# Kernel optimization log

Measured on AMD Instinct MI355X. Metric: run time of the kernel, lower is better.

## Reference

```python
"""Two layers of a parallel-branch hybrid decoder trunk (Griffin-style gated merge).

Input  x: (BATCH, SEQ, D_MODEL) float32 residual stream.
Output   : (BATCH, SEQ, D_MODEL) residual stream after DEPTH layers.

Each layer:
  h = RMSNorm(x)
  one combined projection h @ w_in -> columns for four causal mixers + four gate blocks
    A: S5 complex-diagonal SSM (32 groups x 16 ch, 64-dim state each), ZOH, associative scan, GELU+GLU
    B: multi-scale causal mean pooling (windows 2/4/8/16) minus token, per-group linear, per-channel scale
    C: Conformer conv module: GLU -> causal depthwise conv (31) -> LayerNorm -> swish
    D: chunked gMLP spatial gating: u * (W_s v + b), W_s lower-triangular 128x128 per head
  each branch -> D_MODEL via its own projection, merged by per-channel sigmoid gates, one output projection
  x = x + RMSNorm(mix)
  x = x + RMSNorm(squared-ReLU MLP(RMSNorm(x)))
"""
import math
import jax, jax.numpy as jnp
from jax import lax

D_MODEL = 2048
BATCH = 4
SEQ = 2048
DEPTH = 2

N_BRANCH = 4
W_BRANCH = D_MODEL // 4
W_SSM = W_BRANCH
W_POOL = W_BRANCH
W_CONV = W_BRANCH
W_GMLP = W_BRANCH
SSM_GROUP = 16
SSM_GROUPS = W_SSM // SSM_GROUP
SSM_STATE = 64
POOL_WINDOWS = (2, 4, 8, 16)
POOL_GROUPS = len(POOL_WINDOWS)
POOL_GW = W_POOL // POOL_GROUPS
CONV_WIDTH = 31
GMLP_CHUNK = 128
GMLP_HEADS = 4
GMLP_HD = W_GMLP // GMLP_HEADS
D_FF = 4 * D_MODEL
EPS = 1e-6

OFF_SSM = 0
OFF_POOL = OFF_SSM + W_SSM
OFF_CONV = OFF_POOL + W_POOL
OFF_GMLP = OFF_CONV + 2 * W_CONV
OFF_GATE = OFF_GMLP + 2 * W_GMLP
IN_COLS = OFF_GATE + N_BRANCH * D_MODEL


def rms_norm(x, g):
    xf = x.astype(jnp.float32)
    y = xf * lax.rsqrt(jnp.mean(xf * xf, axis=-1, keepdims=True) + EPS)
    return (y * g.astype(jnp.float32)).astype(x.dtype)


def layer_norm(x, g, b):
    xf = x.astype(jnp.float32)
    mu = jnp.mean(xf, axis=-1, keepdims=True)
    xc = xf - mu
    var = jnp.mean(xc * xc, axis=-1, keepdims=True)
    y = xc * lax.rsqrt(var + EPS)
    return (y * g.astype(jnp.float32) + b.astype(jnp.float32)).astype(x.dtype)


def s5_mixer(u, a_re, a_im, log_dt, b_re, b_im, c_re, c_im, d_skip, w_glu):
    nb, L, _ = u.shape
    uf = u.astype(jnp.float32)
    ug = uf.reshape(nb, L, SSM_GROUPS, SSM_GROUP)
    dt = jnp.exp(log_dt.astype(jnp.float32))[:, None]
    ar = a_re.astype(jnp.float32)
    ai = a_im.astype(jnp.float32)
    mag = jnp.exp(ar * dt)
    ang = ai * dt
    lr = mag * jnp.cos(ang)
    li = mag * jnp.sin(ang)
    den = ar * ar + ai * ai
    fr = ((lr - 1.0) * ar + li * ai) / den
    fi = (li * ar - (lr - 1.0) * ai) / den
    br = b_re.astype(jnp.float32)
    bi = b_im.astype(jnp.float32)
    bbr = fr[:, :, None] * br - fi[:, :, None] * bi
    bbi = fr[:, :, None] * bi + fi[:, :, None] * br
    bur = jnp.einsum('gnp,blgp->blgn', bbr, ug)
    bui = jnp.einsum('gnp,blgp->blgn', bbi, ug)
    lam_r = jnp.broadcast_to(lr, bur.shape)
    lam_i = jnp.broadcast_to(li, bur.shape)

    def combine(e1, e2):
        a1r, a1i, b1r, b1i = e1
        a2r, a2i, b2r, b2i = e2
        return (a1r * a2r - a1i * a2i,
                a1r * a2i + a1i * a2r,
                a2r * b1r - a2i * b1i + b2r,
                a2r * b1i + a2i * b1r + b2i)

    _, _, sr, si = lax.associative_scan(combine, (lam_r, lam_i, bur, bui), axis=1)
    y = (jnp.einsum('gpn,blgn->blgp', c_re.astype(jnp.float32), sr)
         - jnp.einsum('gpn,blgn->blgp', c_im.astype(jnp.float32), si))
    y = y.reshape(nb, L, W_SSM) + d_skip.astype(jnp.float32) * uf
    z = jax.nn.gelu(y)
    zg = z @ w_glu.astype(jnp.float32)
    out = zg[..., :W_SSM] * jax.nn.sigmoid(zg[..., W_SSM:])
    return out.astype(u.dtype)


def pool_mixer(u, w_pool, pool_scale):
    nb, L, _ = u.shape
    uf = u.astype(jnp.float32)
    cs = jnp.pad(jnp.cumsum(uf, axis=1), ((0, 0), (1, 0), (0, 0)))
    t = jnp.arange(L)
    outs = []
    for gi, w in enumerate(POOL_WINDOWS):
        c = cs[:, :, gi * POOL_GW:(gi + 1) * POOL_GW]
        upper = c[:, 1:]
        lower = jnp.pad(c[:, :L + 1 - w], ((0, 0), (w - 1, 0), (0, 0)))
        count = jnp.minimum(t + 1, w).astype(jnp.float32)[None, :, None]
        mean = (upper - lower) / count
        outs.append(mean - uf[:, :, gi * POOL_GW:(gi + 1) * POOL_GW])
    pooled = jnp.stack(outs, axis=2)
    mixed = jnp.einsum('blgc,gcd->blgd', pooled, w_pool.astype(jnp.float32))
    out = mixed.reshape(nb, L, W_POOL) * pool_scale.astype(jnp.float32)
    return out.astype(u.dtype)


def conv_mixer(val, gate, w_dw, b_dw, ln_g, ln_b):
    v = val * jax.nn.sigmoid(gate)
    kern = w_dw.astype(v.dtype).reshape(CONV_WIDTH, 1, W_CONV)
    y = lax.conv_general_dilated(v, kern, window_strides=(1,), padding=[(CONV_WIDTH - 1, 0)],
                                 dimension_numbers=('NWC', 'WIO', 'NWC'),
                                 feature_group_count=W_CONV)
    y = y + b_dw.astype(y.dtype)
    y = layer_norm(y, ln_g, ln_b)
    return jax.nn.silu(y)


def gmlp_mixer(u, v, ln_g, ln_b, w_s, b_s):
    nb, L, _ = u.shape
    u = jax.nn.gelu(u)
    v = layer_norm(jax.nn.gelu(v), ln_g, ln_b)
    nc = L // GMLP_CHUNK
    vc = v.reshape(nb, nc, GMLP_CHUNK, GMLP_HEADS, GMLP_HD)
    mask = jnp.tril(jnp.ones((GMLP_CHUNK, GMLP_CHUNK), dtype=bool))
    ws = jnp.where(mask[None], w_s, jnp.zeros_like(w_s))
    sv = jnp.einsum('hts,bcshd->bcthd', ws, vc) + jnp.transpose(b_s)[None, None, :, :, None]
    return u * sv.reshape(nb, L, W_GMLP).astype(u.dtype)


def setup_inputs(seed: int = 0) -> dict:
    key = jax.random.key(seed)
    ks = iter(jax.random.split(key, 40))

    def nrm(shape, scale):
        return jax.random.normal(next(ks), shape, jnp.float32) * scale

    def gain(shape):
        return 1.0 + nrm(shape, 0.02)

    G, N, P = SSM_GROUPS, SSM_STATE, SSM_GROUP
    x = jax.random.normal(next(ks), (BATCH, SEQ, D_MODEL), jnp.float32)
    a_re = -0.5 + nrm((DEPTH, G, N), 0.01)
    a_im = jnp.pi * jnp.arange(N, dtype=jnp.float32)[None, None, :] + nrm((DEPTH, G, N), 0.01)
    log_dt = jax.random.uniform(next(ks), (DEPTH, G), jnp.float32,
                                minval=math.log(1e-3), maxval=math.log(1e-1))
    return {
        'x': x,
        'g_pre_mix': gain((DEPTH, D_MODEL)),
        'w_in': nrm((DEPTH, D_MODEL, IN_COLS), D_MODEL ** -0.5),
        'ssm_a_re': a_re,
        'ssm_a_im': a_im,
        'ssm_log_dt': log_dt,
        'ssm_b_re': nrm((DEPTH, G, N, P), (2 * P) ** -0.5),
        'ssm_b_im': nrm((DEPTH, G, N, P), (2 * P) ** -0.5),
        'ssm_c_re': nrm((DEPTH, G, P, N), (2 * N) ** -0.5),
        'ssm_c_im': nrm((DEPTH, G, P, N), (2 * N) ** -0.5),
        'ssm_d': nrm((DEPTH, W_SSM), 1.0),
        'ssm_w_glu': nrm((DEPTH, W_SSM, 2 * W_SSM), W_SSM ** -0.5),
        'pool_w': nrm((DEPTH, POOL_GROUPS, POOL_GW, POOL_GW), POOL_GW ** -0.5),
        'pool_scale': gain((DEPTH, W_POOL)),
        'conv_w': nrm((DEPTH, CONV_WIDTH, W_CONV), CONV_WIDTH ** -0.5),
        'conv_b': nrm((DEPTH, W_CONV), 0.02),
        'conv_ln_g': gain((DEPTH, W_CONV)),
        'conv_ln_b': nrm((DEPTH, W_CONV), 0.02),
        'gmlp_ln_g': gain((DEPTH, W_GMLP)),
        'gmlp_ln_b': nrm((DEPTH, W_GMLP), 0.02),
        'gmlp_ws': nrm((DEPTH, GMLP_HEADS, GMLP_CHUNK, GMLP_CHUNK), GMLP_CHUNK ** -0.5),
        'gmlp_bs': gain((DEPTH, GMLP_HEADS, GMLP_CHUNK)),
        'w_branch': nrm((DEPTH, N_BRANCH, W_BRANCH, D_MODEL), W_BRANCH ** -0.5),
        'w_o': nrm((DEPTH, D_MODEL, D_MODEL), D_MODEL ** -0.5),
        'g_post_mix': gain((DEPTH, D_MODEL)),
        'g_pre_mlp': gain((DEPTH, D_MODEL)),
        'w_ff1': nrm((DEPTH, D_MODEL, D_FF), D_MODEL ** -0.5),
        'w_ff2': nrm((DEPTH, D_FF, D_MODEL), D_FF ** -0.5),
        'g_post_mlp': gain((DEPTH, D_MODEL)),
    }


def reference(x, g_pre_mix, w_in, ssm_a_re, ssm_a_im, ssm_log_dt, ssm_b_re, ssm_b_im,
              ssm_c_re, ssm_c_im, ssm_d, ssm_w_glu, pool_w, pool_scale, conv_w, conv_b,
              conv_ln_g, conv_ln_b, gmlp_ln_g, gmlp_ln_b, gmlp_ws, gmlp_bs, w_branch, w_o,
              g_post_mix, g_pre_mlp, w_ff1, w_ff2, g_post_mlp):
    nb, L, _ = x.shape
    for l in range(DEPTH):
        h = rms_norm(x, g_pre_mix[l])
        proj = h @ w_in[l]
        y_ssm = s5_mixer(proj[..., OFF_SSM:OFF_SSM + W_SSM], ssm_a_re[l], ssm_a_im[l],
                         ssm_log_dt[l], ssm_b_re[l], ssm_b_im[l], ssm_c_re[l], ssm_c_im[l],
                         ssm_d[l], ssm_w_glu[l])
        y_pool = pool_mixer(proj[..., OFF_POOL:OFF_POOL + W_POOL], pool_w[l], pool_scale[l])
        y_conv = conv_mixer(proj[..., OFF_CONV:OFF_CONV + W_CONV],
                            proj[..., OFF_CONV + W_CONV:OFF_GMLP],
                            conv_w[l], conv_b[l], conv_ln_g[l], conv_ln_b[l])
        y_gmlp = gmlp_mixer(proj[..., OFF_GMLP:OFF_GMLP + W_GMLP],
                            proj[..., OFF_GMLP + W_GMLP:OFF_GATE],
                            gmlp_ln_g[l], gmlp_ln_b[l], gmlp_ws[l], gmlp_bs[l])
        ys = jnp.stack([y_ssm, y_pool, y_conv, y_gmlp], axis=2)
        yb = jnp.einsum('blkc,kcd->blkd', ys, w_branch[l])
        gates = jax.nn.sigmoid(
            proj[..., OFF_GATE:].reshape(nb, L, N_BRANCH, D_MODEL).astype(jnp.float32))
        merged = jnp.sum(yb.astype(jnp.float32) * gates, axis=2).astype(x.dtype)
        mix = merged @ w_o[l]
        x = x + rms_norm(mix, g_post_mix[l])
        h2 = rms_norm(x, g_pre_mlp[l])
        f = jnp.square(jax.nn.relu(h2 @ w_ff1[l])) @ w_ff2[l]
        x = x + rms_norm(f, g_post_mlp[l])
    return x
```

## Files before the change

### kernel.hip

```cpp
#include <hip/hip_runtime.h>
#include <hip/hip_cooperative_groups.h>
#include <cstdio>
#include <cstdint>
namespace cg = cooperative_groups;

namespace pg8 {
#define PG8_LAS __attribute__((address_space(3)))
typedef unsigned short bf16_t;
typedef short bf16x8 __attribute__((ext_vector_type(8)));
typedef float f32x4 __attribute__((ext_vector_type(4)));
typedef unsigned u32x4 __attribute__((ext_vector_type(4)));
typedef unsigned u32x2 __attribute__((ext_vector_type(2)));
constexpr int BM = 256, BK = 64, HALF = 128, HTB = HALF * BK * 2  , STAGE_BYTES = 8 * HTB, NXCD = 8, WGM = 8;

__host__ __device__ __forceinline__ int lds_byte(int r, int c) { const int st = (r >> 4) * 2 + (c >> 5), rr = r & 15, cc = c & 31, ob = rr * 64 + cc * 2; return st * 1024 + (ob ^ (((ob >> 9) & 1) << 5)); }
__host__ __device__ __forceinline__ void stage_rc(int b, int& R, int& C) { const int st = b / 1024, sb = b % 1024, swz = sb ^ (((sb >> 9) & 1) << 5); R = (st >> 1) * 16 + swz / 64; C = (st & 1) * 32 + (swz % 64) / 2; }
__host__ __device__ __forceinline__ int perm32(int rho) { const int n = rho >> 4, i = rho & 15; return 8 * (i >> 2) + 4 * n + (i & 3); }

struct Unit { int pm, pn, seg; };
struct Gemm { const bf16_t* A; const bf16_t* Bt; int M, N, K, lda, ldb, a_pn_off; };

struct StaticOrder {
    int nM, nN, nwg, G, c, reps;
    __host__ __device__ void init(int M, int N, int G_, int c_) { nM = M / BM; nN = N / BM; nwg = nM * nN; G = G_; c = c_; reps = 1; }
    __host__ __device__ bool next(int i, Unit& u) const {
        if (c < 0 || c >= nwg) return false; { const int nc = (nwg - c + G - 1) / G; if (i >= reps * nc) return false; i = i % nc; }
        const long L = (long)i * G + c;
        int wgid = (int)L; { const int q = nwg / NXCD, r = nwg % NXCD, xcd = wgid % NXCD, off = wgid / NXCD; wgid = (xcd < r ? xcd * (q + 1) : r * (q + 1) + (xcd - r) * q) + off; }
        const int nig = WGM * nN, gid = wgid / nig, fm = gid * WGM, gsz = (nM - fm) < WGM ? (nM - fm) : WGM;
        u.pm = fm + ((wgid % nig) % gsz); u.pn = (wgid % nig) / gsz; u.seg = 0; return true;
    }
    __device__ __forceinline__ void a_ready(const Unit&) const {}
    __device__ __forceinline__ void done(const Unit&) const {}
};
struct SegOrder : StaticOrder {
    __host__ __device__ bool next(int i, Unit& u) const { if (!StaticOrder::next(i >> 2, u)) return false; u.seg = i & 3; return true; }
};

__device__ __forceinline__ unsigned cvt_pk_bf16(float lo, float hi) { unsigned r; asm volatile("v_cvt_pk_bf16_f32 %0, %1, %2" : "=v"(r) : "v"(lo), "v"(hi)); return r; }
__device__ __forceinline__ float bf_lo(unsigned w) { return __uint_as_float(w << 16); }
__device__ __forceinline__ float bf_hi(unsigned w) { return __uint_as_float(w & 0xffff0000u); }
__device__ __forceinline__ float sigm(float x) { return __builtin_amdgcn_rcpf(1.0f + __expf(-x)); }

struct EpiF32 {
    static constexpr bool PERM = false, AFTER_DRAIN = false, KHOOK = false;
    float* C; int ldc;
    __device__ __forceinline__ void operator()(f32x4 (&acc)[2][2][4][2], const Unit& u, int wr, int wc, int fr, int fq) const {
        const int row0 = u.pm * BM + wr * 64 + fr, col0 = u.pn * BM + wc * 32 + 4 * fq;
#pragma unroll
        for (int ai = 0; ai < 2; ++ai)
#pragma unroll
            for (int m = 0; m < 4; ++m) { float* rowp = C + (size_t)(row0 + ai * HALF + m * 16) * ldc + col0;
#pragma unroll
                for (int bj = 0; bj < 2; ++bj)
#pragma unroll
                    for (int n = 0; n < 2; ++n) *(f32x4*)(rowp + bj * HALF + n * 16) = acc[ai][bj][m][n]; }
    }
};
template <int ACT> struct EpiBf16 {
    static constexpr bool PERM = true, AFTER_DRAIN = false, KHOOK = false;
    bf16_t* O; int ldc; bf16_t* O2; int ldc2; const float* scale; int coff;
    __device__ __forceinline__ void operator()(f32x4 (&acc)[2][2][4][2], const Unit& u, int wr, int wc, int fr, int fq) const {
        const int row0 = u.pm * BM + wr * 64 + fr; int colt = u.pn * BM; bf16_t* base = O; int ld = ldc; bool sg = false;
        if (ACT == 0 && u.pn >= 12) { base = O2; ld = ldc2; colt -= 12 * BM; sg = true; }
        const int col0 = colt + wc * 32 + 8 * fq + (ACT == 2 ? coff : 0), scol0 = u.pn * BM + wc * 32 + 8 * fq;
#pragma unroll
        for (int ai = 0; ai < 2; ++ai)
#pragma unroll
            for (int m = 0; m < 4; ++m) { bf16_t* rowp = base + (size_t)(row0 + ai * HALF + m * 16) * ld + col0;
#pragma unroll
                for (int bj = 0; bj < 2; ++bj) { f32x4 v0 = acc[ai][bj][m][0], v1 = acc[ai][bj][m][1];
                    if (ACT == 0) { if (sg) {
#pragma unroll
                        for (int j = 0; j < 4; ++j) { v0[j] = sigm(fmaxf(v0[j], -30.f)); v1[j] = sigm(fmaxf(v1[j], -30.f)); } } }
                    if (ACT == 1) {
#pragma unroll
                        for (int j = 0; j < 4; ++j) { const float a = fmaxf(v0[j], 0.f), b = fmaxf(v1[j], 0.f); v0[j] = a * a; v1[j] = b * b; } }
                    if (ACT == 2) { const f32x4 s0 = *(const f32x4*)(scale + scol0 + bj * HALF), s1 = *(const f32x4*)(scale + scol0 + bj * HALF + 4); v0 = v0 * s0; v1 = v1 * s1; }
                    u32x4 w; w.x = cvt_pk_bf16(v0[0], v0[1]); w.y = cvt_pk_bf16(v0[2], v0[3]); w.z = cvt_pk_bf16(v1[0], v1[1]); w.w = cvt_pk_bf16(v1[2], v1[3]);
                    *(u32x4*)(rowp + bj * HALF) = w; } }
    }
};
struct EpiGlu {
    static constexpr bool PERM = true, AFTER_DRAIN = false, KHOOK = false;
    bf16_t* O; int ldc;
    __device__ __forceinline__ void operator()(f32x4 (&acc)[2][2][4][2], const Unit& u, int wr, int wc, int fr, int fq) const {
        const int row0 = u.pm * BM + wr * 64 + fr, col0 = u.pn * HALF + wc * 32 + 8 * fq;
#pragma unroll
        for (int ai = 0; ai < 2; ++ai)
#pragma unroll
            for (int m = 0; m < 4; ++m) { bf16_t* rowp = O + (size_t)(row0 + ai * HALF + m * 16) * ldc + col0;
                f32x4 v0 = acc[ai][0][m][0], v1 = acc[ai][0][m][1]; const f32x4 g0 = acc[ai][1][m][0], g1 = acc[ai][1][m][1];
#pragma unroll
                for (int j = 0; j < 4; ++j) { v0[j] *= sigm(g0[j]); v1[j] *= sigm(g1[j]); }
                u32x4 w; w.x = cvt_pk_bf16(v0[0], v0[1]); w.y = cvt_pk_bf16(v0[2], v0[3]); w.z = cvt_pk_bf16(v1[0], v1[1]); w.w = cvt_pk_bf16(v1[2], v1[3]);
                *(u32x4*)rowp = w; }
    }
};
struct EpiBranch {
    static constexpr bool PERM = true, AFTER_DRAIN = false, KHOOK = true;
    bf16_t* O; int ldc; const bf16_t* Gt;
    __device__ __forceinline__ void khook(f32x4 (&acc)[2][2][4][2], const Unit& u, int seg, int wr, int wc, int fr, int fq) const {
        int row0 = u.pm * BM + wr * 64 + fr, col0 = u.pn * BM + wc * 32 + 8 * fq;
        asm volatile("" : "+v"(row0), "+v"(col0));
        const bool lastseg = (seg >= 3); const int nxt = lastseg ? 0 : 2048;
#pragma unroll
        for (int ai = 0; ai < 2; ++ai)
#pragma unroll
            for (int m = 0; m < 4; ++m) {
#pragma unroll
                for (int bj = 0; bj < 2; ++bj) { const bf16_t* gp = Gt + (size_t)(row0 + ai * HALF + m * 16) * 8192 + seg * 2048 + col0 + bj * HALF;
                    const u32x4 a = *(const u32x4*)gp; const u32x4 b = *(const u32x4*)(gp + nxt);
                    f32x4 r0 = (f32x4){bf_lo(a.x), bf_hi(a.x), bf_lo(a.y), bf_hi(a.y)}, r1 = (f32x4){bf_lo(a.z), bf_hi(a.z), bf_lo(a.w), bf_hi(a.w)};
                    f32x4 q0 = (f32x4){bf_lo(b.x), bf_hi(b.x), bf_lo(b.y), bf_hi(b.y)}, q1 = (f32x4){bf_lo(b.z), bf_hi(b.z), bf_lo(b.w), bf_hi(b.w)};
#pragma unroll
                    for (int j = 0; j < 4; ++j) { q0[j] = lastseg ? 1.0f : __builtin_amdgcn_rcpf(q0[j]); q1[j] = lastseg ? 1.0f : __builtin_amdgcn_rcpf(q1[j]); }
                    acc[ai][bj][m][0] = acc[ai][bj][m][0] * (r0 * q0); acc[ai][bj][m][1] = acc[ai][bj][m][1] * (r1 * q1); }
                asm volatile("" ::: "memory"); }
    }
    __device__ __forceinline__ void operator()(f32x4 (&acc)[2][2][4][2], const Unit& u, int wr, int wc, int fr, int fq) const {
        khook(acc, u, u.seg, wr, wc, fr, fq);
        if (u.seg != 3) return;
        const int row0 = u.pm * BM + wr * 64 + fr, col0 = u.pn * BM + wc * 32 + 8 * fq;
#pragma unroll
        for (int ai = 0; ai < 2; ++ai)
#pragma unroll
            for (int m = 0; m < 4; ++m) { bf16_t* rowp = O + (size_t)(row0 + ai * HALF + m * 16) * ldc + col0;
#pragma unroll
                for (int bj = 0; bj < 2; ++bj) { const f32x4 v0 = acc[ai][bj][m][0], v1 = acc[ai][bj][m][1];
                    u32x4 w; w.x = cvt_pk_bf16(v0[0], v0[1]); w.y = cvt_pk_bf16(v0[2], v0[3]); w.z = cvt_pk_bf16(v1[0], v1[1]); w.w = cvt_pk_bf16(v1[2], v1[3]);
                    *(u32x4*)(rowp + bj * HALF) = w; } }
    }
};
template <class Epi, class Sched, bool ALIGN_EPI = false, bool SP2 = false>
__device__ __forceinline__ void gemm_phase(PG8_LAS unsigned char* lds, const Gemm g, const Sched& S, const Epi& E, const int wave_in, const int lane_in) {
    int tid = wave_in * 64 + lane_in; asm volatile("" : "+v"(tid));
    const int wid = wave_in, lane = tid & 63, wr = wid >> 2, wc = wid & 3, fr = lane & 15, fq = lane >> 4;
    const int K = g.K, nt = K / BK;
    unsigned voffA[2], voffB[2];
#pragma unroll
    for (int i = 0; i < 2; ++i) { int R, C; stage_rc(tid * 16 + i * 8192, R, C); const int Rb = Epi::PERM ? ((R & ~31) + perm32(R & 31)) : R;
        voffA[i] = (unsigned)(R * g.lda + C) * 2u; voffB[i] = (unsigned)(Rb * g.ldb + C) * 2u; }
    constexpr unsigned kstep = BK * 2;
    const unsigned hstepA = (unsigned)HALF * g.lda * 2u, hstepB = (unsigned)HALF * g.ldb * 2u;
    const unsigned tstepA = 2u * hstepA, tstepB = 2u * hstepB;
    const unsigned pnoff = (unsigned)g.a_pn_off * 2u;
    const unsigned ldsw = (unsigned)wid * 1024u;
    const int aoff = lds_byte(wr * 64 + fr, fq * 8), boff = lds_byte(wc * 32 + fr, fq * 8);
#define PG8_SA(b, h) (((b) * 2 + (h)) * HTB)
#define PG8_SB(b, h) ((4 + (b) * 2 + (h)) * HTB)
#define PG8_STAGE(bufoff, gbase, voff) do { _Pragma("unroll") for (int _i = 0; _i < 2; ++_i) \
        __builtin_amdgcn_global_load_lds((const unsigned*)((const char*)(gbase) + (voff)[_i]), (PG8_LAS unsigned*)(lds + (bufoff) + ldsw + _i * 8192), 16, 0, 0); } while (0)
#define PG8_LDA(dst, b, h) do { _Pragma("unroll") for (int m = 0; m < 4; ++m) _Pragma("unroll") for (int k = 0; k < 2; ++k) dst[m][k] = *(const PG8_LAS bf16x8*)(lds + PG8_SA(b, h) + aoff + m * 2048 + k * 1024); } while (0)
#define PG8_LDB(dst, b, h) do { _Pragma("unroll") for (int n = 0; n < 2; ++n) _Pragma("unroll") for (int k = 0; k < 2; ++k) dst[n][k] = *(const PG8_LAS bf16x8*)(lds + PG8_SB(b, h) + boff + n * 2048 + k * 1024); } while (0)
#define PG8_MMA(ai, bj, At, Bt) do { __builtin_amdgcn_s_setprio(1); _Pragma("unroll") for (int m = 0; m < 4; ++m) _Pragma("unroll") for (int n = 0; n < 2; ++n) _Pragma("unroll") for (int k = 0; k < 2; ++k) \
        acc[ai][bj][m][n] = __builtin_amdgcn_mfma_f32_16x16x32_bf16(Bt[n][k], At[m][k], acc[ai][bj][m][n], 0, 0, 0); __builtin_amdgcn_s_setprio(0); } while (0)
#define PG8_WAIT_V(n) asm volatile("s_waitcnt vmcnt(" #n ")" ::: "memory")
#define PG8_WAIT_L(n) asm volatile("s_waitcnt lgkmcnt(" #n ")" ::: "memory")
#define PG8_BAR __builtin_amdgcn_s_barrier()
#define PG8_SCHED __builtin_amdgcn_sched_barrier(0)
    Unit cur, nxt; int ui = 0;
    if (!S.next(0, cur)) return;
    f32x4 acc[2][2][4][2];
#pragma unroll
    for (int a = 0; a < 2; ++a)
#pragma unroll
        for (int b = 0; b < 2; ++b)
#pragma unroll
            for (int m = 0; m < 4; ++m)
#pragma unroll
                for (int n = 0; n < 2; ++n) acc[a][b][m][n] = (f32x4){0.f, 0.f, 0.f, 0.f};
    bf16x8 At[4][2], B0[2][2], B1[2][2];
    const unsigned segoff = Epi::KHOOK ? (unsigned)K * 2u : 0u;
    const char* cA = (const char*)g.A + ((unsigned)cur.pm * tstepA + (unsigned)cur.pn * pnoff + (unsigned)cur.seg * segoff); const char* cB = (const char*)g.Bt + ((unsigned)cur.pn * tstepB + (unsigned)cur.seg * segoff);
    S.a_ready(cur);
    if constexpr (SP2) {
        PG8_STAGE(PG8_SB(0, 0), cB, voffB); PG8_STAGE(PG8_SB(0, 1), cB + hstepB, voffB); PG8_STAGE(PG8_SA(0, 0), cA, voffA); PG8_STAGE(PG8_SA(0, 1), cA + hstepA, voffA);
        if (wr == 1) PG8_BAR;
        PG8_WAIT_V(2); PG8_BAR;
        PG8_STAGE(PG8_SB(1, 0), cB + kstep, voffB); PG8_STAGE(PG8_SA(1, 0), cA + kstep, voffA); PG8_STAGE(PG8_SB(1, 1), cB + hstepB + kstep, voffB);
        PG8_WAIT_V(6); PG8_BAR;
    } else {
        PG8_STAGE(PG8_SB(0, 0), cB, voffB); PG8_STAGE(PG8_SA(0, 0), cA, voffA); PG8_STAGE(PG8_SB(0, 1), cB + hstepB, voffB); PG8_STAGE(PG8_SA(0, 1), cA + hstepA, voffA);
        if (wr == 1) PG8_BAR;
        PG8_WAIT_V(4); PG8_BAR;
        PG8_STAGE(PG8_SB(1, 0), cB + kstep, voffB); PG8_STAGE(PG8_SA(1, 0), cA + kstep, voffA); PG8_STAGE(PG8_SB(1, 1), cB + hstepB + kstep, voffB);
        PG8_WAIT_V(6); PG8_BAR;
    }
    for (;;) {
        const bool has_next = S.next(ui + 1, nxt);
        const char* nA = has_next ? (const char*)g.A + ((unsigned)nxt.pm * tstepA + (unsigned)nxt.pn * pnoff + (unsigned)nxt.seg * segoff) : cA; const char* nB = has_next ? (const char*)g.Bt + ((unsigned)nxt.pn * tstepB + (unsigned)nxt.seg * segoff) : cB;
        for (int t = 0; t < nt; t += 2) {
            const bool last = (t == nt - 2);
            const char* a1 = cA + (unsigned)(t + 1) * kstep;
            const char* a2 = last ? nA : cA + (unsigned)(t + 2) * kstep; const char* b2 = last ? nB : cB + (unsigned)(t + 2) * kstep;
            const char* a3 = a2 + kstep; const char* b3 = b2 + kstep;
            if (last && has_next) S.a_ready(nxt);
            if constexpr (SP2) {
            PG8_LDB(B0, 0, 0); PG8_LDB(B1, 0, 1); PG8_SCHED; PG8_LDA(At, 0, 0); PG8_STAGE(PG8_SA(1, 1), a1 + hstepA, voffA);
            PG8_WAIT_V(8); PG8_WAIT_L(0); PG8_BAR; PG8_MMA(0, 0, At, B0); PG8_MMA(0, 1, At, B1); PG8_BAR; PG8_SCHED;
            PG8_LDA(At, 0, 1); PG8_STAGE(PG8_SB(0, 0), b2, voffB); PG8_STAGE(PG8_SB(0, 1), b2 + hstepB, voffB); PG8_STAGE(PG8_SA(0, 0), a2, voffA);
            PG8_WAIT_V(8); PG8_WAIT_L(0); PG8_BAR; PG8_MMA(1, 0, At, B0); PG8_MMA(1, 1, At, B1); PG8_BAR; PG8_SCHED;
            PG8_LDB(B0, 1, 0); PG8_LDB(B1, 1, 1); PG8_SCHED; PG8_LDA(At, 1, 0); PG8_STAGE(PG8_SA(0, 1), a2 + hstepA, voffA);
            PG8_WAIT_V(8); PG8_WAIT_L(0); PG8_BAR; PG8_MMA(0, 0, At, B0); PG8_MMA(0, 1, At, B1); PG8_BAR; PG8_SCHED;
            PG8_LDA(At, 1, 1); PG8_STAGE(PG8_SB(1, 0), b3, voffB); PG8_STAGE(PG8_SB(1, 1), b3 + hstepB, voffB); PG8_STAGE(PG8_SA(1, 0), a3, voffA);
            PG8_WAIT_V(8); PG8_WAIT_L(0); PG8_BAR; PG8_MMA(1, 0, At, B0); PG8_MMA(1, 1, At, B1); PG8_BAR; PG8_SCHED;
            } else {
            PG8_LDB(B0, 0, 0); PG8_SCHED; PG8_LDA(At, 0, 0); PG8_STAGE(PG8_SA(1, 1), a1 + hstepA, voffA);
            PG8_WAIT_L(8); PG8_BAR; PG8_WAIT_L(0); PG8_MMA(0, 0, At, B0); PG8_BAR; PG8_SCHED;
            PG8_LDB(B1, 0, 1); PG8_STAGE(PG8_SB(0, 0), b2, voffB);
            PG8_BAR; PG8_WAIT_L(0); PG8_MMA(0, 1, At, B1); PG8_BAR;
            PG8_LDA(At, 0, 1); PG8_STAGE(PG8_SA(0, 0), a2, voffA);
            PG8_BAR; PG8_WAIT_L(0); PG8_MMA(1, 0, At, B0); PG8_BAR; PG8_SCHED;
            PG8_STAGE(PG8_SB(0, 1), b2 + hstepB, voffB);
            PG8_WAIT_V(6); PG8_BAR; PG8_MMA(1, 1, At, B1); PG8_BAR;
            PG8_LDB(B0, 1, 0); PG8_SCHED; PG8_LDA(At, 1, 0); PG8_STAGE(PG8_SA(0, 1), a2 + hstepA, voffA);
            PG8_WAIT_L(8); PG8_BAR; PG8_WAIT_L(0); PG8_MMA(0, 0, At, B0); PG8_BAR; PG8_SCHED;
            PG8_LDB(B1, 1, 1); PG8_STAGE(PG8_SB(1, 0), b3, voffB);
            PG8_BAR; PG8_WAIT_L(0); PG8_MMA(0, 1, At, B1); PG8_BAR;
            PG8_LDA(At, 1, 1); PG8_STAGE(PG8_SA(1, 0), a3, voffA);
            PG8_BAR; PG8_WAIT_L(0); PG8_MMA(1, 0, At, B0); PG8_BAR; PG8_SCHED;
            PG8_STAGE(PG8_SB(1, 1), b3 + hstepB, voffB);
            PG8_WAIT_V(6); PG8_BAR; PG8_MMA(1, 1, At, B1); PG8_BAR;
            }
        }
        if constexpr (ALIGN_EPI) { if (wr == 0) PG8_BAR; }
        if constexpr (!Epi::AFTER_DRAIN) { int l2; asm volatile("v_mbcnt_lo_u32_b32 %0, -1, 0\n\tv_mbcnt_hi_u32_b32 %0, -1, %0" : "=v"(l2)); E(acc, cur, wr, wc, l2 & 15, l2 >> 4); S.done(cur); }
        if (!has_next) break;
        if (!Epi::KHOOK || cur.seg == 3)
#pragma unroll
        for (int a = 0; a < 2; ++a)
#pragma unroll
            for (int b = 0; b < 2; ++b)
#pragma unroll
                for (int m = 0; m < 4; ++m)
#pragma unroll
                    for (int n = 0; n < 2; ++n) acc[a][b][m][n] = (f32x4){0.f, 0.f, 0.f, 0.f};
        cur = nxt; cA = nA; cB = nB; ++ui;
        if constexpr (ALIGN_EPI) { if (wr == 1) PG8_BAR; }
    }
    PG8_WAIT_V(0);
    if constexpr (!ALIGN_EPI) { if (wr == 0) PG8_BAR; }
    PG8_BAR;
    if constexpr (Epi::AFTER_DRAIN) { E.fused(acc, cur, wr, wc, fr, fq, lds, wid, lane); S.done(cur); }
#undef PG8_SA
#undef PG8_SB
#undef PG8_STAGE
#undef PG8_LDA
#undef PG8_LDB
#undef PG8_MMA
#undef PG8_WAIT_V
#undef PG8_WAIT_L
#undef PG8_BAR
#undef PG8_SCHED
}
}

constexpr int DM = 2048, NB = 4, SEQ = 2048, MTOK = NB * SEQ, DEPTH = 2;
constexpr int WBR = 512, INC = 11264, PCOLS = 3072, DFF = 8192;
constexpr float EPS = 1e-6f;
constexpr int NTHREADS = 512, NWAVES = 8;
constexpr int LDS_BYTES = 147456, LDS_ST_OFF = 147392;

constexpr size_t MiB = (size_t)1 << 20;
constexpr size_t WS_WIN = 0, WS_WFF1 = 88 * MiB, WS_WFF2 = 152 * MiB, WS_WO = 216 * MiB, WS_WBR = 232 * MiB, WS_WGLU = 248 * MiB, WS_WPOOL = 250 * MiB, WS_SEND = 251 * MiB;
constexpr size_t WS_BAR = 253 * MiB;
constexpr size_t WS_H = 254 * MiB, WS_P = 286 * MiB, WS_G = 334 * MiB, WS_YS = 462 * MiB, WS_Z = 494 * MiB, WS_POOLED = 502 * MiB, WS_MERGED = 510 * MiB, WS_MIX = 542 * MiB, WS_END = 606 * MiB;
constexpr size_t L_WIN = (size_t)INC * DM * 2, L_WFF = (size_t)DFF * DM * 2, L_WSQ = (size_t)DM * DM * 2, L_WGLU = (size_t)1024 * 512 * 2, L_WPOOL = (size_t)512 * 256 * 2;

typedef unsigned short bf16;
#define LAS __attribute__((address_space(3)))
typedef unsigned v4u __attribute__((ext_vector_type(4)));
typedef unsigned v2u __attribute__((ext_vector_type(2)));
typedef float v4f __attribute__((ext_vector_type(4)));
typedef float v2f __attribute__((ext_vector_type(2)));

struct Params { const float* in[29]; float* out; unsigned char* ws; };
typedef const Params __attribute__((address_space(4)))* KP;
__device__ __forceinline__ KP kargs() { KP q = (KP)__builtin_amdgcn_kernarg_segment_ptr(); asm volatile("" : "+s"(q)); return q; }

__device__ __forceinline__ unsigned f2bf(float f) { unsigned u = __float_as_uint(f); return (u + 0x7fffu + ((u >> 16) & 1u)) >> 16; }
__device__ __forceinline__ unsigned pk2(float lo, float hi) { return f2bf(lo) | (f2bf(hi) << 16); }
__device__ __forceinline__ float bflo(unsigned w) { return __uint_as_float(w << 16); }
__device__ __forceinline__ float bfhi(unsigned w) { return __uint_as_float(w & 0xffff0000u); }
__device__ __forceinline__ float bf1(const bf16* p) { return __uint_as_float(((unsigned)*p) << 16); }
__device__ __forceinline__ float sigmoid_f(float x) { return 1.0f / (1.0f + __expf(-x)); }
__device__ __forceinline__ float gelu_tanh(float x) { const float y = 1.5957691216057308f * (x + 0.044715f * x * x * x); return x / (1.0f + __expf(-y)); }
__device__ __forceinline__ float wave_sum(float v, int lane) {
#pragma unroll
    for (int o = 1; o < 64; o <<= 1) v += __builtin_bit_cast(float, __builtin_amdgcn_ds_bpermute((lane ^ o) << 2, __builtin_bit_cast(int, v)));
    return v;
}
#define LDS_WAIT() asm volatile("s_waitcnt lgkmcnt(0)" ::: "memory")

__device__ __forceinline__ void transpose_item(const float* W, int K, int N, bf16* WT, LAS float* scr, int item, int lane, int mode) {
    const int nblk = N / 32, kb = item / nblk, nb = item % nblk, k0 = 64 * kb, n0 = 32 * nb;
    int src0 = n0; if (mode == 1) { const int pn = n0 >> 8, bj = (n0 >> 7) & 1, j0 = n0 & 127; src0 = bj * 512 + pn * 128 + j0; }
#pragma unroll 8
    for (int i = 0; i < 32; ++i) { const int kk = 2 * i + (lane >> 5); scr[kk * 33 + (lane & 31)] = W[(size_t)(k0 + kk) * N + src0 + (lane & 31)]; }
    LDS_WAIT();
    const int c = lane & 7;
#pragma unroll
    for (int j = 0; j < 4; ++j) { const int n = (lane >> 3) + 8 * j; const LAS float* s = scr + (8 * c) * 33 + n;
        v4u o; o.x = pk2(s[0 * 33], s[1 * 33]); o.y = pk2(s[2 * 33], s[3 * 33]); o.z = pk2(s[4 * 33], s[5 * 33]); o.w = pk2(s[6 * 33], s[7 * 33]);
        *(v4u*)(WT + (size_t)(n0 + n) * K + k0 + 8 * c) = o; }
    LDS_WAIT();
}

__device__ __forceinline__ void rms_row_to_bf16(const float* xrow, const float* g, bf16* orow, int lane) {
    const v4f* xr = (const v4f*)xrow + lane; v4f v[8]; float s = 0.f;
#pragma unroll
    for (int j = 0; j < 8; ++j) { v[j] = xr[64 * j]; s += (v[j].x * v[j].x + v[j].y * v[j].y) + (v[j].z * v[j].z + v[j].w * v[j].w); }
    const float r = rsqrtf(wave_sum(s, lane) * (1.f / DM) + EPS);
    const v4f* gr = (const v4f*)g + lane; v2u* o8 = (v2u*)orow + lane;
#pragma unroll
    for (int j = 0; j < 8; ++j) { const v4f gg = gr[64 * j]; v2u o; o.x = pk2(v[j].x * r * gg.x, v[j].y * r * gg.y); o.y = pk2(v[j].z * r * gg.z, v[j].w * r * gg.w); o8[64 * j] = o; }
}
__device__ __forceinline__ void resid_norm_row(const float* yrow, const float* xi, float* xo, const float* g1, const float* g2, bf16* hn, int lane) {
    const v4f* yr = (const v4f*)yrow + lane; const v4f* xr = (const v4f*)xi + lane; v4f v[8]; float s = 0.f;
#pragma unroll
    for (int j = 0; j < 8; ++j) { v[j] = yr[64 * j]; s += (v[j].x * v[j].x + v[j].y * v[j].y) + (v[j].z * v[j].z + v[j].w * v[j].w); }
    const float r = rsqrtf(wave_sum(s, lane) * (1.f / DM) + EPS);
    const v4f* gr = (const v4f*)g1 + lane; v4f* xw = (v4f*)xo + lane; float s2 = 0.f;
#pragma unroll
    for (int j = 0; j < 8; ++j) { const v4f gg = gr[64 * j]; const v4f xx = xr[64 * j]; v[j] = xx + v[j] * r * gg; xw[64 * j] = v[j]; s2 += (v[j].x * v[j].x + v[j].y * v[j].y) + (v[j].z * v[j].z + v[j].w * v[j].w); }
    if (hn) { const float r2 = rsqrtf(wave_sum(s2, lane) * (1.f / DM) + EPS); const v4f* g2r = (const v4f*)g2 + lane; v2u* o8 = (v2u*)hn + lane;
#pragma unroll
        for (int j = 0; j < 8; ++j) { const v4f gg = g2r[64 * j]; v2u o; o.x = pk2(v[j].x * r2 * gg.x, v[j].y * r2 * gg.y); o.y = pk2(v[j].z * r2 * gg.z, v[j].w * r2 * gg.w); o8[64 * j] = o; } }
}

__device__ __forceinline__ void ssm_params(KP p, int l, int g, int n, float& lr, float& li, float (&bbr)[16], float (&bbi)[16]) {
    const float ar = p->in[3][(l * 32 + g) * 64 + n], ai = p->in[4][(l * 32 + g) * 64 + n];
    const float dt = expf(p->in[5][l * 32 + g]);
    const float mag = expf(ar * dt), ang = ai * dt;
    lr = mag * cosf(ang); li = mag * sinf(ang);
    const float den = ar * ar + ai * ai;
    const float fr = ((lr - 1.0f) * ar + li * ai) / den, fi = (li * ar - (lr - 1.0f) * ai) / den;
    const v4f* br = (const v4f*)(p->in[6] + ((size_t)(l * 32 + g) * 64 + n) * 16); const v4f* bi = (const v4f*)(p->in[7] + ((size_t)(l * 32 + g) * 64 + n) * 16);
#pragma unroll
    for (int q = 0; q < 4; ++q) { const v4f a = br[q], b = bi[q];
#pragma unroll
        for (int j = 0; j < 4; ++j) { bbr[4 * q + j] = fr * a[j] - fi * b[j]; bbi[4 * q + j] = fr * b[j] + fi * a[j]; } }
}
#define SSM_BU(t, br_, bi_) do { br_ = 0.f; bi_ = 0.f; _Pragma("unroll") for (int j = 0; j < 8; ++j) { const unsigned w_ = (unsigned)__builtin_amdgcn_readlane((int)ur[j], (t)); const float ua_ = bflo(w_), ub_ = bfhi(w_); \
        br_ = fmaf(bbr[2 * j], ua_, br_); br_ = fmaf(bbr[2 * j + 1], ub_, br_); bi_ = fmaf(bbi[2 * j], ua_, bi_); bi_ = fmaf(bbi[2 * j + 1], ub_, bi_); } } while (0)

__device__ __forceinline__ void ssm_pass1_job(KP p, int l, int job, int wave, int lane, const bf16* P, float* Send) {
    const int co = job & 3, g = (job >> 2) & 31, b = job >> 7, chunk = co * 8 + wave;
    float lr, li, bbr[16], bbi[16]; ssm_params(p, l, g, lane, lr, li, bbr, bbi);
    const size_t row0 = (size_t)b * SEQ + chunk * 64;
    const v4u* up = (const v4u*)(P + (row0 + lane) * PCOLS + g * 16);
    const v4u u0 = up[0], u1 = up[1]; const unsigned ur[8] = {u0.x, u0.y, u0.z, u0.w, u1.x, u1.y, u1.z, u1.w};
    float sr = 0.f, si = 0.f;
#pragma unroll 1
    for (int t = 0; t < 64; ++t) { float br_, bi_; SSM_BU(t, br_, bi_); const float nr = lr * sr - li * si + br_, ni = lr * si + li * sr + bi_; sr = nr; si = ni; }
    *(v2f*)(Send + ((size_t)((b * 32 + g) * 32 + chunk) * 64 + lane) * 2) = (v2f){sr, si};
}
__device__ __forceinline__ void ssm_pass2_job(KP p, int l, int job, int tid, int wave, int lane, const bf16* P, const float* Send, bf16* Z, LAS unsigned char* lds) {
    const int co = job & 3, g = (job >> 2) & 31, b = job >> 7, chunk = co * 8 + wave;
    LAS float* Cr = (LAS float*)lds; LAS float* Ci = (LAS float*)(lds + 4224);
    LAS float* Sr = (LAS float*)(lds + 8448 + wave * 8448); LAS float* Si = Sr + 16 * 65;
    for (int i = tid; i < 1024; i += NTHREADS) { const int pp = i >> 6, n = i & 63; Cr[pp * 65 + n] = p->in[8][(size_t)(l * 32 + g) * 1024 + i]; Ci[pp * 65 + n] = p->in[9][(size_t)(l * 32 + g) * 1024 + i]; }
    __syncthreads();
    float lr, li, bbr[16], bbi[16]; ssm_params(p, l, g, lane, lr, li, bbr, bbi);
    float pr = lr, pi = li;
#pragma unroll
    for (int q = 0; q < 6; ++q) { const float nr = pr * pr - pi * pi, ni = 2.f * pr * pi; pr = nr; pi = ni; }
    float sr = 0.f, si = 0.f;
    { const v2f* se = (const v2f*)Send + (size_t)((b * 32 + g) * 32) * 64 + lane;
      for (int c = 0; c < chunk; ++c) { const v2f e = se[(size_t)c * 64]; const float nr = pr * sr - pi * si + e.x, ni = pr * si + pi * sr + e.y; sr = nr; si = ni; } }
    const size_t row0 = (size_t)b * SEQ + chunk * 64;
    const v4u* up = (const v4u*)(P + (row0 + lane) * PCOLS + g * 16);
    const v4u u0 = up[0], u1 = up[1]; const unsigned ur[8] = {u0.x, u0.y, u0.z, u0.w, u1.x, u1.y, u1.z, u1.w};
    const int pp = lane & 15, tq = lane >> 4; const float dsk = p->in[10][l * 512 + g * 16 + pp];
#pragma unroll 1
    for (int sub = 0; sub < 4; ++sub) {
#pragma unroll 1
        for (int tt = 0; tt < 16; ++tt) { float br_, bi_; SSM_BU(sub * 16 + tt, br_, bi_); const float nr = lr * sr - li * si + br_, ni = lr * si + li * sr + bi_; sr = nr; si = ni; Sr[tt * 65 + lane] = sr; Si[tt * 65 + lane] = si; }
        LDS_WAIT(); __builtin_amdgcn_wave_barrier();
        float y[4] = {0.f, 0.f, 0.f, 0.f};
#pragma unroll 4
        for (int n = 0; n < 64; ++n) { const float cr = Cr[pp * 65 + n], ci = Ci[pp * 65 + n];
#pragma unroll
            for (int i = 0; i < 4; ++i) { y[i] = fmaf(cr, Sr[(tq * 4 + i) * 65 + n], y[i]); y[i] = fmaf(-ci, Si[(tq * 4 + i) * 65 + n], y[i]); } }
#pragma unroll
        for (int i = 0; i < 4; ++i) { const size_t row = row0 + sub * 16 + tq * 4 + i; const float uv = bf1(P + row * PCOLS + g * 16 + pp);
            Z[row * 512 + g * 16 + pp] = (bf16)f2bf(gelu_tanh(y[i] + dsk * uv)); }
        LDS_WAIT(); __builtin_amdgcn_wave_barrier();
    }
    __syncthreads();
}

__device__ __forceinline__ void pool_job(int job, int tid, const bf16* P, bf16* pooled) {
    const int b = job >> 6, t0 = (job & 63) * 32, c = tid, w = 2 << (c >> 7);
    const bf16* U = P + (size_t)b * SEQ * PCOLS + 512 + c;
    float sum = 0.f;
    for (int tt = t0 - w + 1; tt < t0; ++tt) if (tt >= 0) sum += bf1(U + (size_t)tt * PCOLS);
    for (int t = t0; t < t0 + 32; ++t) {
        const float ut = bf1(U + (size_t)t * PCOLS); sum += ut;
        const int cnt = (t + 1 < w) ? (t + 1) : w;
        pooled[((size_t)b * SEQ + t) * 512 + c] = (bf16)f2bf(sum / (float)cnt - ut);
        const int tl = t - w + 1; if (tl >= 0) sum -= bf1(U + (size_t)tl * PCOLS);
    }
}

__device__ __forceinline__ void conv_job(KP p, int l, int job, int tid, int wave, int lane, const bf16* P, bf16* ys, LAS unsigned char* lds) {
    const int b = job >> 7, t0 = (job & 127) * 16, c = tid;
    LAS float* Y = (LAS float*)lds;
    float v[46];
    const bf16* base = P + (size_t)b * SEQ * PCOLS + 1024 + c;
#pragma unroll
    for (int j = 0; j < 46; ++j) { const int tt = t0 - 30 + j; float x = 0.f; if (tt >= 0) { const float val = bf1(base + (size_t)tt * PCOLS), gate = bf1(base + (size_t)tt * PCOLS + 512); x = val * sigmoid_f(gate); } v[j] = x; }
    float y[16]; const float cb = p->in[15][l * 512 + c];
#pragma unroll
    for (int t = 0; t < 16; ++t) y[t] = cb;
#pragma unroll
    for (int k = 0; k < 31; ++k) { const float wk = p->in[14][(size_t)(l * 31 + k) * 512 + c];
#pragma unroll
        for (int t = 0; t < 16; ++t) y[t] = fmaf(wk, v[t + k], y[t]); }
#pragma unroll
    for (int t = 0; t < 16; ++t) Y[t * 512 + c] = y[t];
    __syncthreads();
#pragma unroll
    for (int q = 0; q < 2; ++q) { const int t = wave * 2 + q;
        const v4f a = *(const LAS v4f*)(Y + t * 512 + 8 * lane), bq = *(const LAS v4f*)(Y + t * 512 + 8 * lane + 4);
        float x[8] = {a.x, a.y, a.z, a.w, bq.x, bq.y, bq.z, bq.w};
        float s = 0.f;
#pragma unroll
        for (int i = 0; i < 8; ++i) s += x[i];
        const float mu = wave_sum(s, lane) * (1.f / 512.f); float s2 = 0.f;
#pragma unroll
        for (int i = 0; i < 8; ++i) { x[i] -= mu; s2 += x[i] * x[i]; }
        const float rstd = rsqrtf(wave_sum(s2, lane) * (1.f / 512.f) + EPS);
        const float* lg = p->in[16] + l * 512 + 8 * lane; const float* lb = p->in[17] + l * 512 + 8 * lane;
        float o[8];
#pragma unroll
        for (int i = 0; i < 8; ++i) { const float z = x[i] * rstd * lg[i] + lb[i]; o[i] = z * sigmoid_f(z); }
        v4u w; w.x = pk2(o[0], o[1]); w.y = pk2(o[2], o[3]); w.z = pk2(o[4], o[5]); w.w = pk2(o[6], o[7]);
        *(v4u*)(ys + ((size_t)b * SEQ + t0 + t) * DM + 1024 + 8 * lane) = w; }
    __syncthreads();
}

__device__ __forceinline__ void gmlp_job(KP p, int l, int job, int tid, int wave, int lane, const bf16* P, bf16* ys, LAS unsigned char* lds) {
    const int h = job & 3; const size_t row0 = (size_t)(job >> 2) * 128;
    LAS float* vn = (LAS float*)lds;
    for (int tt = 0; tt < 16; ++tt) { const int s = wave * 16 + tt;
        const v4u raw = *(const v4u*)(P + (row0 + s) * PCOLS + 2560 + 8 * lane);
        float x[8] = {bflo(raw.x), bfhi(raw.x), bflo(raw.y), bfhi(raw.y), bflo(raw.z), bfhi(raw.z), bflo(raw.w), bfhi(raw.w)};
        float sm = 0.f;
#pragma unroll
        for (int i = 0; i < 8; ++i) { x[i] = gelu_tanh(x[i]); sm += x[i]; }
        const float mu = wave_sum(sm, lane) * (1.f / 512.f); float s2 = 0.f;
#pragma unroll
        for (int i = 0; i < 8; ++i) { x[i] -= mu; s2 += x[i] * x[i]; }
        const float rstd = rsqrtf(wave_sum(s2, lane) * (1.f / 512.f) + EPS);
        if ((lane >> 4) == h) { const float* lg = p->in[18] + l * 512 + 8 * lane; const float* lb = p->in[19] + l * 512 + 8 * lane;
            v4f o0, o1;
#pragma unroll
            for (int i = 0; i < 4; ++i) { o0[i] = x[i] * rstd * lg[i] + lb[i]; o1[i] = x[4 + i] * rstd * lg[4 + i] + lb[4 + i]; }
            *(LAS v4f*)(vn + s * 128 + 8 * (lane & 15)) = o0; *(LAS v4f*)(vn + s * 128 + 8 * (lane & 15) + 4) = o1; } }
    __syncthreads();
    const int d = tid & 127, tg = __builtin_amdgcn_readfirstlane(tid >> 7);
    const float* Wsh = p->in[20] + (size_t)(l * 4 + h) * 128 * 128; const float* bs = p->in[21] + (l * 4 + h) * 128;
#pragma unroll 1
    for (int jj = 0; jj < 8; ++jj) {
        float acc[4] = {0.f, 0.f, 0.f, 0.f};
        const int tb = jj * 16 + tg, smax = tb + 12;
        for (int s4 = 0; s4 <= (smax >> 2); ++s4) { const int s = 4 * s4;
            const float v0 = vn[(s + 0) * 128 + d], v1 = vn[(s + 1) * 128 + d], v2 = vn[(s + 2) * 128 + d], v3 = vn[(s + 3) * 128 + d];
#pragma unroll
            for (int i = 0; i < 4; ++i) { const int t = tb + 4 * i; const v4f w = *(const v4f*)(Wsh + t * 128 + s);
                const float w0 = (s + 0 <= t) ? w.x : 0.f, w1 = (s + 1 <= t) ? w.y : 0.f, w2 = (s + 2 <= t) ? w.z : 0.f, w3 = (s + 3 <= t) ? w.w : 0.f;
                acc[i] += (w0 * v0 + w1 * v1) + (w2 * v2 + w3 * v3); } }
#pragma unroll
        for (int i = 0; i < 4; ++i) { const int t = tb + 4 * i; const float uu = gelu_tanh(bf1(P + (row0 + t) * PCOLS + 2048 + h * 128 + d));
            ys[(row0 + t) * DM + 1536 + h * 128 + d] = (bf16)f2bf(uu * (acc[i] + bs[t])); } }
    __syncthreads();
}


#define XB_TMO      128
#define XB_XCNT(j)  (256  + 64 * (j))
#define XB_XSUB(j)  (1280 + 64 * (j))
#define XB_XGEN(j)  (2304 + 64 * (j))
#define XB_TOP      3328
#define XB_TOPGEN   3392
#define XCD_BAR_WORDS 3456
#define XB_SPIN_CAP (1u << 18)
__device__ __forceinline__ unsigned xb_ld(unsigned* p)              { return __hip_atomic_load(p, __ATOMIC_RELAXED, __HIP_MEMORY_SCOPE_AGENT); }
__device__ __forceinline__ unsigned xb_add(unsigned* p, unsigned v) { return __hip_atomic_fetch_add(p, v, __ATOMIC_RELAXED, __HIP_MEMORY_SCOPE_AGENT); }
__device__ __forceinline__ unsigned xb_xcc_id() { return (unsigned)__builtin_amdgcn_s_getreg((3 << 11) | 20) & 0xFu; }
#define XB_SPIN(cond, bar) do { unsigned _sp = 0; while (cond) { __builtin_amdgcn_s_sleep(1); \
    if ((++_sp & 255u) == 0u) { if (xb_ld(&(bar)[XB_TMO])) break; if (_sp > XB_SPIN_CAP) { atomicAdd(&(bar)[XB_TMO], 1u); break; } } } } while (0)
__device__ __forceinline__ void xcd_barrier_complete(unsigned* bar, unsigned x, unsigned G, unsigned& nloc, unsigned& nx) {
    unsigned sum, cnt, mine, sp = 0u;
    for (;;) {
        sum = 0u; cnt = 0u; mine = 0u;
#pragma unroll
        for (unsigned j = 0; j < 16; ++j) { const unsigned c = xb_ld(&bar[XB_XCNT(j)]); sum += c; cnt += (c > 0u) ? 1u : 0u; mine = (j == x) ? c : mine; }
        if (sum == G) break;
        __builtin_amdgcn_s_sleep(1);
        if ((++sp & 255u) == 0u) { if (xb_ld(&bar[XB_TMO])) break; if (sp > XB_SPIN_CAP) { atomicAdd(&bar[XB_TMO], 1u); break; } }
    }
    nloc = mine > 0u ? mine : 1u; nx = cnt > 0u ? cnt : 1u;
}
__device__ __forceinline__ void xcd_barrier(unsigned* bar, volatile LAS unsigned* st, bool first, unsigned G) {
    asm volatile("s_waitcnt vmcnt(0)" ::: "memory");
    __syncthreads();
    if (first) {
        const unsigned x = xb_xcc_id();
        __builtin_amdgcn_s_waitcnt(0);
        unsigned nloc = st[0], nx = st[1];
        if (nloc == 0u) { xcd_barrier_complete(bar, x, G, nloc, nx); st[0] = nloc; st[1] = nx; }
        const unsigned old = xb_add(&bar[XB_XSUB(x)], 1u);
        const unsigned gen = old / nloc;
        if (old + 1u == (gen + 1u) * nloc) {
            __builtin_amdgcn_fence(__ATOMIC_RELEASE, "agent");
            asm volatile("s_waitcnt vmcnt(0)" ::: "memory");
            const unsigned og = xb_add(&bar[XB_TOP], 1u);
            const unsigned tg = og / nx;
            if (og + 1u == (tg + 1u) * nx) xb_add(&bar[XB_TOPGEN], 1u);
            else XB_SPIN(xb_ld(&bar[XB_TOPGEN]) == tg, bar);
            __builtin_amdgcn_fence(__ATOMIC_ACQUIRE, "agent");
            xb_add(&bar[XB_XGEN(x)], 1u);
            asm volatile("s_waitcnt vmcnt(0)" ::: "memory");
        } else {
            XB_SPIN(xb_ld(&bar[XB_XGEN(x)]) == gen, bar);
            __builtin_amdgcn_fence(__ATOMIC_ACQUIRE, "agent");
            asm volatile("s_waitcnt vmcnt(0)" ::: "memory");
        }
    }
    __syncthreads();
}

#ifndef PHMASK
#define PHMASK 0xFFFFFFFFu
#endif
#ifndef PHREP
#define PHREP 0u
#endif
#define NREP(k) (1 + (int)((PHREP >> (k)) & 1u))
#define PH_BEGIN() KP p = kargs(); int wave = wave_s; asm volatile("" : "+s"(wave)); int lane; asm volatile("v_mbcnt_lo_u32_b32 %0, -1, 0\n\tv_mbcnt_hi_u32_b32 %0, -1, %0" : "=v"(lane)); const int tid = wave * 64 + lane; \
    int bid = blockIdx.x, G = gridDim.x; asm volatile("" : "+s"(bid), "+s"(G)); const int gw = bid * NWAVES + wave, NGW = G * NWAVES; unsigned char* ws = p->ws; (void)lane; (void)gw; (void)NGW; (void)ws
#define GRID_BAR() do { KP q_ = kargs(); int w_ = wave_s; asm volatile("" : "+s"(w_)); int l_; asm volatile("v_mbcnt_lo_u32_b32 %0, -1, 0\n\tv_mbcnt_hi_u32_b32 %0, -1, %0" : "=v"(l_)); \
    xcd_barrier((unsigned*)(q_->ws + WS_BAR), (volatile LAS unsigned*)(lds + LDS_ST_OFF), (w_ == 0 && l_ == 0), (unsigned)gridDim.x); } while (0)
__global__ void __launch_bounds__(NTHREADS, 2) hybrid_fwd(Params p_unused) {
    extern __shared__ __attribute__((aligned(16))) unsigned char lds_raw[];
    LAS unsigned char* lds = (LAS unsigned char*)lds_raw;
    cg::grid_group grid = cg::this_grid();
    const int wave_s = __builtin_amdgcn_readfirstlane((int)threadIdx.x >> 6);

    { PH_BEGIN(); if (tid < 2) ((LAS unsigned*)(lds + LDS_ST_OFF))[tid] = 0u;
      if (bid == 0) for (int i = tid; i < XCD_BAR_WORDS; i += NTHREADS) ((unsigned*)(ws + WS_BAR))[i] = 0u; }
    if (PHMASK & (1u << 0)) { PH_BEGIN();
        LAS float* scr = (LAS float*)(lds + wave * 16384);
        constexpr int I_IN = (DM / 64) * (INC / 32), I_FF1 = (DM / 64) * (DFF / 32), I_FF2 = (DFF / 64) * (DM / 32), I_SQ = (DM / 64) * (DM / 32), I_GLU = (512 / 64) * (1024 / 32);
        constexpr int PER_L = I_IN + I_FF1 + I_FF2 + 2 * I_SQ + I_GLU;
        for (int it0 = gw; it0 < DEPTH * PER_L * NREP(0); it0 += NGW) { const int it = it0 % (DEPTH * PER_L);
            const int l = it / PER_L; int r = it % PER_L;
            if (r < I_IN) { transpose_item(p->in[2] + (size_t)l * DM * INC, DM, INC, (bf16*)(ws + WS_WIN + l * L_WIN), scr, r, lane, 0); continue; } r -= I_IN;
            if (r < I_FF1) { transpose_item(p->in[26] + (size_t)l * DM * DFF, DM, DFF, (bf16*)(ws + WS_WFF1 + l * L_WFF), scr, r, lane, 0); continue; } r -= I_FF1;
            if (r < I_FF2) { transpose_item(p->in[27] + (size_t)l * DFF * DM, DFF, DM, (bf16*)(ws + WS_WFF2 + l * L_WFF), scr, r, lane, 0); continue; } r -= I_FF2;
            if (r < I_SQ) { transpose_item(p->in[23] + (size_t)l * DM * DM, DM, DM, (bf16*)(ws + WS_WO + l * L_WSQ), scr, r, lane, 0); continue; } r -= I_SQ;
            if (r < I_SQ) { transpose_item(p->in[22] + (size_t)l * DM * DM, DM, DM, (bf16*)(ws + WS_WBR + l * L_WSQ), scr, r, lane, 0); continue; } r -= I_SQ;
            transpose_item(p->in[11] + (size_t)l * 512 * 1024, 512, 1024, (bf16*)(ws + WS_WGLU + l * L_WGLU), scr, r, lane, 1);
        }
        for (int i = bid * NTHREADS + tid; i < DEPTH * 512 * 256; i += G * NTHREADS) { const int l = i / (512 * 256), r = i % (512 * 256), n = r >> 8, kk = r & 255, g = n >> 7, d = n & 127, cc = kk - 128 * (g & 1);
            const float v = (cc >= 0 && cc < 128) ? p->in[12][((size_t)(l * 4 + g) * 128 + cc) * 128 + d] : 0.f;
            ((bf16*)(ws + WS_WPOOL + l * L_WPOOL))[r] = (bf16)f2bf(v); }
        for (int m = gw; m < MTOK; m += NGW) rms_row_to_bf16(p->in[0] + (size_t)m * DM, p->in[1], (bf16*)(ws + WS_H) + (size_t)m * DM, lane);
    }
    grid.sync();
    { PH_BEGIN(); if (tid == 0) (void)xb_add(&((unsigned*)(ws + WS_BAR))[XB_XCNT(xb_xcc_id())], 1u); }

#pragma unroll 1
    for (int l = 0; l < DEPTH; ++l) {
        if (PHMASK & (1u << 1)) { PH_BEGIN();
          pg8::Gemm g{(const bf16*)(ws + WS_H), (const bf16*)(ws + WS_WIN + l * L_WIN), MTOK, INC, DM, DM, DM, 0}; pg8::StaticOrder S; S.init(MTOK, INC, G, bid); S.reps = NREP(1);
          pg8::EpiBf16<0> E{(bf16*)(ws + WS_P), PCOLS, (bf16*)(ws + WS_G), 8192, nullptr, 0};
          pg8::gemm_phase<pg8::EpiBf16<0>, pg8::StaticOrder, true, true>(lds, g, S, E, wave, lane); }
        GRID_BAR();
        if (PHMASK & (1u << 2)) { PH_BEGIN();
          const bf16* Pb = (const bf16*)(ws + WS_P); bf16* YS = (bf16*)(ws + WS_YS);
          for (int j0 = bid; j0 < (256 + 512 + 512 + 256) * NREP(2); j0 += G) { const int j = j0 % (256 + 512 + 512 + 256);
            if (j < 256) gmlp_job(p, l, j, tid, wave, lane, Pb, YS, lds);
            else if (j < 768) ssm_pass1_job(p, l, j - 256, wave, lane, Pb, (float*)(ws + WS_SEND));
            else if (j < 1280) conv_job(p, l, j - 768, tid, wave, lane, Pb, YS, lds);
            else pool_job(j - 1280, tid, Pb, (bf16*)(ws + WS_POOLED));
          } }
        GRID_BAR();
        if (PHMASK & (1u << 3)) { PH_BEGIN();
          for (int j0 = bid; j0 < 512 * NREP(3); j0 += G) ssm_pass2_job(p, l, j0 % 512, tid, wave, lane, (const bf16*)(ws + WS_P), (const float*)(ws + WS_SEND), (bf16*)(ws + WS_Z), lds); }
        GRID_BAR();
        if (PHMASK & (1u << 4)) { PH_BEGIN();
          const bool split = (G >= 192);
          pg8::Gemm g{(const bf16*)(ws + WS_Z), (const bf16*)(ws + WS_WGLU + l * L_WGLU), MTOK, 1024, 512, 512, 512, 0}; pg8::StaticOrder S; S.init(MTOK, 1024, split ? 128 : G, split ? (bid < 128 ? bid : -1) : bid); S.reps = NREP(4);
          pg8::EpiGlu E{(bf16*)(ws + WS_YS), DM};
          pg8::gemm_phase<pg8::EpiGlu, pg8::StaticOrder, true, true>(lds, g, S, E, wave, lane); }
        if (PHMASK & (1u << 4)) { PH_BEGIN();
          const bool split = (G >= 192);
          pg8::Gemm g{(const bf16*)(ws + WS_POOLED), (const bf16*)(ws + WS_WPOOL + l * L_WPOOL), MTOK, 512, 256, 512, 256, 256}; pg8::StaticOrder S; S.init(MTOK, 512, split ? 64 : G, split ? ((bid >= 128 && bid < 192) ? bid - 128 : -1) : bid); S.reps = NREP(4);
          pg8::EpiBf16<2> E{(bf16*)(ws + WS_YS), DM, nullptr, 0, p->in[13] + l * 512, 512};
          pg8::gemm_phase<pg8::EpiBf16<2>, pg8::StaticOrder, true, true>(lds, g, S, E, wave, lane); }
        GRID_BAR();
        if (PHMASK & (1u << 5)) { PH_BEGIN();
          pg8::Gemm g{(const bf16*)(ws + WS_YS), (const bf16*)(ws + WS_WBR + l * L_WSQ), MTOK, DM, 512, DM, DM, 0}; pg8::SegOrder S; S.init(MTOK, DM, G, bid); S.reps = NREP(5);
          pg8::EpiBranch E{(bf16*)(ws + WS_MERGED), DM, (const bf16*)(ws + WS_G)};
          pg8::gemm_phase<pg8::EpiBranch, pg8::SegOrder, true, true>(lds, g, S, E, wave, lane); }
        GRID_BAR();
        if (PHMASK & (1u << 6)) { PH_BEGIN();
          pg8::Gemm g{(const bf16*)(ws + WS_MERGED), (const bf16*)(ws + WS_WO + l * L_WSQ), MTOK, DM, DM, DM, DM, 0}; pg8::StaticOrder S; S.init(MTOK, DM, G, bid); S.reps = NREP(6);
          pg8::EpiF32 E{(float*)(ws + WS_MIX), DM};
          pg8::gemm_phase<pg8::EpiF32, pg8::StaticOrder, true, true>(lds, g, S, E, wave, lane); }
        GRID_BAR();
        if (PHMASK & (1u << 7)) { PH_BEGIN();
          const float* xin = (l == 0) ? p->in[0] : p->out; float* xo = p->out; const float* MIX = (const float*)(ws + WS_MIX); bf16* Hb = (bf16*)(ws + WS_H);
          for (int m = gw; m < MTOK; m += NGW) resid_norm_row(MIX + (size_t)m * DM, xin + (size_t)m * DM, xo + (size_t)m * DM, p->in[24] + l * DM, p->in[25] + l * DM, Hb + (size_t)m * DM, lane); }
        GRID_BAR();
        if (PHMASK & (1u << 8)) { PH_BEGIN();
          pg8::Gemm g{(const bf16*)(ws + WS_H), (const bf16*)(ws + WS_WFF1 + l * L_WFF), MTOK, DFF, DM, DM, DM, 0}; pg8::StaticOrder S; S.init(MTOK, DFF, G, bid); S.reps = NREP(8);
          pg8::EpiBf16<1> E{(bf16*)(ws + WS_G), DFF, nullptr, 0, nullptr, 0};
          pg8::gemm_phase<pg8::EpiBf16<1>, pg8::StaticOrder, true, true>(lds, g, S, E, wave, lane); }
        GRID_BAR();
        if (PHMASK & (1u << 9)) { PH_BEGIN();
          pg8::Gemm g{(const bf16*)(ws + WS_G), (const bf16*)(ws + WS_WFF2 + l * L_WFF), MTOK, DM, DFF, DFF, DFF, 0}; pg8::StaticOrder S; S.init(MTOK, DM, G, bid); S.reps = NREP(9);
          pg8::EpiF32 E{(float*)(ws + WS_MIX), DM};
          pg8::gemm_phase<pg8::EpiF32, pg8::StaticOrder, true, true>(lds, g, S, E, wave, lane); }
        GRID_BAR();
        if (PHMASK & (1u << 10)) { PH_BEGIN();
          const bool more = (l + 1 < DEPTH); float* xo = p->out; const float* MIX = (const float*)(ws + WS_MIX); bf16* Hb = (bf16*)(ws + WS_H);
          for (int m = gw; m < MTOK; m += NGW) resid_norm_row(MIX + (size_t)m * DM, xo + (size_t)m * DM, xo + (size_t)m * DM, p->in[28] + l * DM, more ? p->in[1] + (l + 1) * DM : nullptr, more ? Hb + (size_t)m * DM : nullptr, lane); }
        if (l + 1 < DEPTH) GRID_BAR();
    }
}

extern "C" void kernel_launch(void* const* d_in, const int* in_sizes, int n_in, void* d_out, int out_size, void* d_ws, size_t ws_size, hipStream_t stream) {
    static int grid = 0;
    if (grid == 0) {
        if (n_in != 29 || out_size != MTOK * DM || ws_size < WS_END) { fprintf(stderr, "kernel_launch: unexpected shapes (n_in %d, out %d, ws %zu < %zu)\n", n_in, out_size, ws_size, (size_t)WS_END); grid = -1; return; }
        int dev = 0, cus = 0, per_cu = 0;
        if (hipGetDevice(&dev) != hipSuccess || hipDeviceGetAttribute(&cus, hipDeviceAttributeMultiprocessorCount, dev) != hipSuccess) { grid = -1; return; }
        if (hipFuncSetAttribute((const void*)hybrid_fwd, hipFuncAttributeMaxDynamicSharedMemorySize, LDS_BYTES) != hipSuccess) { fprintf(stderr, "kernel_launch: hipFuncSetAttribute failed\n"); grid = -1; return; }
        if (hipOccupancyMaxActiveBlocksPerMultiprocessor(&per_cu, (const void*)hybrid_fwd, NTHREADS, LDS_BYTES) != hipSuccess || per_cu < 1) { fprintf(stderr, "kernel_launch: occupancy query says %d blocks/CU\n", per_cu); (void)hipGetLastError(); grid = -1; return; }
        grid = cus * per_cu; if (grid > 256) grid = 256;
    }
    if (grid < 0) return;
    Params p{};
    for (int i = 0; i < 29; ++i) p.in[i] = (const float*)d_in[i];
    p.out = (float*)d_out; p.ws = (unsigned char*)d_ws;
    void* args[] = {&p};
    hipError_t e = hipLaunchCooperativeKernel((const void*)hybrid_fwd, dim3(grid), dim3(NTHREADS), args, LDS_BYTES, stream);
    if (e != hipSuccess) fprintf(stderr, "cooperative launch failed: %s (grid %d)\n", hipGetErrorString(e), grid);
}
```

Baseline: 2.900 ms.

## Recast S5 scan as chunked MFMA matmuls, MFMA gMLP gating, register-window pooling

The two-pass scalar S5 scan is replaced by one chunked formulation. Precomputed per-group tables (intra-chunk kernel Km, state-entry matrix W1t, state-readout matrix W2t, and Lambda^64) are built once at setup, and each job then does the work with MFMA bf16 matmuls plus a short 32-step inter-chunk recurrence, which removes a grid barrier and the separate pass2 phase. The gMLP spatial gating moves from scalar FMA loops to MFMA on a transposed bf16 LDS tile, with batched wave reductions. Pooling loads a 47-element window into registers instead of running a sliding sum. The cost is extra workspace and precompute, and bf16 rounding of the SSM kernel matrices may reduce accuracy.

```diff
diff --git a/kernel.hip b/kernel.hip
--- a/kernel.hip
+++ b/kernel.hip
@@ -265,7 +265,8 @@
 constexpr size_t MiB = (size_t)1 << 20;
 constexpr size_t WS_WIN = 0, WS_WFF1 = 88 * MiB, WS_WFF2 = 152 * MiB, WS_WO = 216 * MiB, WS_WBR = 232 * MiB, WS_WGLU = 248 * MiB, WS_WPOOL = 250 * MiB, WS_SEND = 251 * MiB;
 constexpr size_t WS_BAR = 253 * MiB;
-constexpr size_t WS_H = 254 * MiB, WS_P = 286 * MiB, WS_G = 334 * MiB, WS_YS = 462 * MiB, WS_Z = 494 * MiB, WS_POOLED = 502 * MiB, WS_MERGED = 510 * MiB, WS_MIX = 542 * MiB, WS_END = 606 * MiB;
+constexpr size_t WS_H = 254 * MiB, WS_P = 286 * MiB, WS_G = 334 * MiB, WS_YS = 462 * MiB, WS_Z = 494 * MiB, WS_POOLED = 502 * MiB, WS_MERGED = 510 * MiB, WS_MIX = 542 * MiB, WS_END = 640 * MiB;
+constexpr size_t WS_KMAT = 606 * MiB, WS_W1T = 608 * MiB, WS_W2T = 624 * MiB, WS_L64 = WS_SEND;
 constexpr size_t L_WIN = (size_t)INC * DM * 2, L_WFF = (size_t)DFF * DM * 2, L_WSQ = (size_t)DM * DM * 2, L_WGLU = (size_t)1024 * 512 * 2, L_WPOOL = (size_t)512 * 256 * 2;
 
 typedef unsigned short bf16;
@@ -329,79 +330,118 @@
         for (int j = 0; j < 8; ++j) { const v4f gg = g2r[64 * j]; v2u o; o.x = pk2(v[j].x * r2 * gg.x, v[j].y * r2 * gg.y); o.y = pk2(v[j].z * r2 * gg.z, v[j].w * r2 * gg.w); o8[64 * j] = o; } }
 }
 
-__device__ __forceinline__ void ssm_params(KP p, int l, int g, int n, float& lr, float& li, float (&bbr)[16], float (&bbi)[16]) {
-    const float ar = p->in[3][(l * 32 + g) * 64 + n], ai = p->in[4][(l * 32 + g) * 64 + n];
-    const float dt = expf(p->in[5][l * 32 + g]);
-    const float mag = expf(ar * dt), ang = ai * dt;
-    lr = mag * cosf(ang); li = mag * sinf(ang);
-    const float den = ar * ar + ai * ai;
-    const float fr = ((lr - 1.0f) * ar + li * ai) / den, fi = (li * ar - (lr - 1.0f) * ai) / den;
-    const v4f* br = (const v4f*)(p->in[6] + ((size_t)(l * 32 + g) * 64 + n) * 16); const v4f* bi = (const v4f*)(p->in[7] + ((size_t)(l * 32 + g) * 64 + n) * 16);
-#pragma unroll
-    for (int q = 0; q < 4; ++q) { const v4f a = br[q], b = bi[q];
-#pragma unroll
-        for (int j = 0; j < 4; ++j) { bbr[4 * q + j] = fr * a[j] - fi * b[j]; bbi[4 * q + j] = fr * b[j] + fi * a[j]; } }
-}
-#define SSM_BU(t, br_, bi_) do { br_ = 0.f; bi_ = 0.f; _Pragma("unroll") for (int j = 0; j < 8; ++j) { const unsigned w_ = (unsigned)__builtin_amdgcn_readlane((int)ur[j], (t)); const float ua_ = bflo(w_), ub_ = bfhi(w_); \
-        br_ = fmaf(bbr[2 * j], ua_, br_); br_ = fmaf(bbr[2 * j + 1], ub_, br_); bi_ = fmaf(bbi[2 * j], ua_, bi_); bi_ = fmaf(bbi[2 * j + 1], ub_, bi_); } } while (0)
-
-__device__ __forceinline__ void ssm_pass1_job(KP p, int l, int job, int wave, int lane, const bf16* P, float* Send) {
-    const int co = job & 3, g = (job >> 2) & 31, b = job >> 7, chunk = co * 8 + wave;
-    float lr, li, bbr[16], bbi[16]; ssm_params(p, l, g, lane, lr, li, bbr, bbi);
-    const size_t row0 = (size_t)b * SEQ + chunk * 64;
-    const v4u* up = (const v4u*)(P + (row0 + lane) * PCOLS + g * 16);
-    const v4u u0 = up[0], u1 = up[1]; const unsigned ur[8] = {u0.x, u0.y, u0.z, u0.w, u1.x, u1.y, u1.z, u1.w};
-    float sr = 0.f, si = 0.f;
+constexpr int SSM_KM_BYTES = 64 * 2 * 16 * 8 * 2;
+typedef short bf16x8v __attribute__((ext_vector_type(8)));
+__device__ __forceinline__ bf16x8v as_bf8(v4u x) { return __builtin_bit_cast(bf16x8v, x); }
+
+__device__ __forceinline__ void ssm_tables_job(KP p, int l, int g, int tid, unsigned char* ws, LAS unsigned char* lds) {
+    LAS float* lm = (LAS float*)lds; LAS float* ang = lm + 64;
+    LAS v2f* Bb = (LAS v2f*)(lds + 1024); LAS v2f* Cc = (LAS v2f*)(lds + 1024 + 8192); LAS v2f* Lpow = (LAS v2f*)(lds + 1024 + 16384);
+    bf16* W1t = (bf16*)(ws + WS_W1T) + (size_t)(l * 32 + g) * 128 * 1024; bf16* W2t = (bf16*)(ws + WS_W2T) + (size_t)(l * 32 + g) * 1024 * 128;
+    bf16* Km = (bf16*)(ws + WS_KMAT) + (size_t)(l * 32 + g) * (SSM_KM_BYTES / 2); v2f* L64 = (v2f*)(ws + WS_L64) + (l * 32 + g) * 64;
+    if (tid < 64) { const int n = tid;
+        const float ar = p->in[3][(l * 32 + g) * 64 + n], ai = p->in[4][(l * 32 + g) * 64 + n], dt = expf(p->in[5][l * 32 + g]);
+        const float lmv = ar * dt, an = ai * dt, mag = expf(lmv), lr = mag * cosf(an), li = mag * sinf(an), den = ar * ar + ai * ai;
+        const float fr = ((lr - 1.0f) * ar + li * ai) / den, fi = (li * ar - (lr - 1.0f) * ai) / den;
+        lm[n] = lmv; ang[n] = an;
+        const float* br = p->in[6] + ((size_t)(l * 32 + g) * 64 + n) * 16; const float* bi = p->in[7] + ((size_t)(l * 32 + g) * 64 + n) * 16;
+        for (int q = 0; q < 16; ++q) Bb[n * 16 + q] = (v2f){fr * br[q] - fi * bi[q], fr * bi[q] + fi * br[q]}; }
+    for (int i = tid; i < 1024; i += NTHREADS) Cc[i] = (v2f){p->in[8][(size_t)(l * 32 + g) * 1024 + i], p->in[9][(size_t)(l * 32 + g) * 1024 + i]};
+    __syncthreads();
+    for (int e = tid; e < 65 * 64; e += NTHREADS) { const int m = e >> 6, n = e & 63; const float mg = expf((float)m * lm[n]), a = (float)m * ang[n]; Lpow[e] = (v2f){mg * cosf(a), mg * sinf(a)}; }
+    __syncthreads();
+    if (tid < 64) L64[tid] = Lpow[64 * 64 + tid];
+    for (int e = tid; e < 4096; e += NTHREADS) { const int n = e & 63, tp = e >> 6; const v2f L = Lpow[(63 - tp) * 64 + n];
+        unsigned re[8], im[8];
+#pragma unroll
+        for (int q = 0; q < 8; ++q) { const v2f b0 = Bb[n * 16 + 2 * q], b1 = Bb[n * 16 + 2 * q + 1];
+            re[q] = pk2(L.x * b0.x - L.y * b0.y, L.x * b1.x - L.y * b1.y); im[q] = pk2(L.x * b0.y + L.y * b0.x, L.x * b1.y + L.y * b1.x); }
+        v4u* o0 = (v4u*)(W1t + (size_t)(2 * n) * 1024 + tp * 16); v4u* o1 = (v4u*)(W1t + (size_t)(2 * n + 1) * 1024 + tp * 16);
+        o0[0] = (v4u){re[0], re[1], re[2], re[3]}; o0[1] = (v4u){re[4], re[5], re[6], re[7]}; o1[0] = (v4u){im[0], im[1], im[2], im[3]}; o1[1] = (v4u){im[4], im[5], im[6], im[7]}; }
+    for (int e = tid; e < 4096; e += NTHREADS) { const int n = e & 63, t = e >> 6; const v2f L = Lpow[(t + 1) * 64 + n];
+        for (int q = 0; q < 16; ++q) { const v2f c = Cc[q * 64 + n]; ((unsigned*)W2t)[((size_t)(t * 16 + q) * 128 + 2 * n) >> 1] = pk2(c.x * L.x - c.y * L.y, -(c.x * L.y + c.y * L.x)); } }
+    for (int it = tid; it < 2048; it += NTHREADS) { const int d = it >> 5, pp = (it >> 1) & 15, h = it & 1;
+        float acc[8] = {0.f, 0.f, 0.f, 0.f, 0.f, 0.f, 0.f, 0.f};
+        for (int n = 0; n < 64; ++n) { const v2f L = Lpow[d * 64 + n], c = Cc[pp * 64 + n]; const float gr = c.x * L.x - c.y * L.y, gi = c.x * L.y + c.y * L.x;
+#pragma unroll
+            for (int q = 0; q < 8; ++q) { const v2f bb = Bb[n * 16 + 8 * h + q]; acc[q] = fmaf(gr, bb.x, acc[q]); acc[q] = fmaf(-gi, bb.y, acc[q]); } }
+        *(v4u*)(Km + (size_t)((d * 2 + h) * 16 + pp) * 8) = (v4u){pk2(acc[0], acc[1]), pk2(acc[2], acc[3]), pk2(acc[4], acc[5]), pk2(acc[6], acc[7])}; }
+    __syncthreads();
+}
+
+__device__ __forceinline__ void ssm_seq_job(KP p, int l, int job, int tid, int wave, int lane, const bf16* P, bf16* Z, unsigned char* ws, LAS unsigned char* lds) {
+    const int g = job & 31, b = job >> 5, fr = lane & 15, fq = lane >> 4;
+    LAS unsigned char* KmL = lds; LAS float* S = (LAS float*)(lds + 32768); LAS unsigned char* Cb = lds + 32768 + 32 * 132 * 4; LAS unsigned char* UL = lds + 32768 + 32 * 132 * 4 + 32 * 272;
+    { const v4u* src = (const v4u*)(ws + WS_KMAT + (size_t)(l * 32 + g) * SSM_KM_BYTES);
+#pragma unroll
+      for (int i = 0; i < 4; ++i) *(LAS v4u*)(KmL + (tid + i * NTHREADS) * 16) = src[tid + i * NTHREADS]; }
+#pragma unroll
+    for (int i = 0; i < 4; ++i) { const int t = tid + i * NTHREADS; const v4u* src = (const v4u*)(P + ((size_t)b * SEQ + t) * PCOLS + g * 16); const v4u x0 = src[0], x1 = src[1];
+        LAS v4u* dst = (LAS v4u*)(UL + (t >> 6) * 2064 + (t & 63) * 32); dst[0] = x0; dst[1] = x1; }
+    __syncthreads();
+    const bf16* W1t = (const bf16*)(ws + WS_W1T) + (size_t)(l * 32 + g) * 128 * 1024; const bf16* W2t = (const bf16*)(ws + WS_W2T) + (size_t)(l * 32 + g) * 1024 * 128;
+    const LAS unsigned char* Ub = UL + fr * 2064 + fq * 16;
+    pg8::f32x4 acc;
+    { v4u w1[32]; const bf16* wb = W1t + (size_t)(16 * wave + fr) * 1024 + 8 * fq;
+#pragma unroll
+      for (int j = 0; j < 32; ++j) w1[j] = *(const v4u*)(wb + 32 * j);
+#pragma unroll
+      for (int rbk = 0; rbk < 2; ++rbk) {
+        acc = (pg8::f32x4){0.f, 0.f, 0.f, 0.f};
+        const LAS unsigned char* ub = Ub + rbk * 16 * 2064;
+#pragma unroll
+        for (int j = 0; j < 32; ++j) { const v4u a = *(const LAS v4u*)(ub + j * 64);
+            acc = __builtin_amdgcn_mfma_f32_16x16x32_bf16(as_bf8(w1[j]), as_bf8(a), acc, 0, 0, 0); }
+        *(LAS pg8::f32x4*)(S + (rbk * 16 + fr) * 132 + 16 * wave + 4 * fq) = acc;
+      } }
+    __syncthreads();
+    if (tid < 64) { const v2f L = ((const v2f*)(ws + WS_L64))[(l * 32 + g) * 64 + tid]; float cr = 0.f, ci = 0.f;
+        for (int c = 0; c < 32; ++c) { *(LAS unsigned*)(Cb + c * 272 + tid * 4) = pk2(cr, ci);
+            const float sr = S[c * 132 + 2 * tid], si = S[c * 132 + 2 * tid + 1]; const float nr = L.x * cr - L.y * ci + sr, ni = L.x * ci + L.y * cr + si; cr = nr; ci = ni; } }
+    __syncthreads();
+    const float4 dsk = *(const float4*)(p->in[10] + l * 512 + g * 16 + 4 * fq);
 #pragma unroll 1
-    for (int t = 0; t < 64; ++t) { float br_, bi_; SSM_BU(t, br_, bi_); const float nr = lr * sr - li * si + br_, ni = lr * si + li * sr + bi_; sr = nr; si = ni; }
-    *(v2f*)(Send + ((size_t)((b * 32 + g) * 32 + chunk) * 64 + lane) * 2) = (v2f){sr, si};
-}
-__device__ __forceinline__ void ssm_pass2_job(KP p, int l, int job, int tid, int wave, int lane, const bf16* P, const float* Send, bf16* Z, LAS unsigned char* lds) {
-    const int co = job & 3, g = (job >> 2) & 31, b = job >> 7, chunk = co * 8 + wave;
-    LAS float* Cr = (LAS float*)lds; LAS float* Ci = (LAS float*)(lds + 4224);
-    LAS float* Sr = (LAS float*)(lds + 8448 + wave * 8448); LAS float* Si = Sr + 16 * 65;
-    for (int i = tid; i < 1024; i += NTHREADS) { const int pp = i >> 6, n = i & 63; Cr[pp * 65 + n] = p->in[8][(size_t)(l * 32 + g) * 1024 + i]; Ci[pp * 65 + n] = p->in[9][(size_t)(l * 32 + g) * 1024 + i]; }
-    __syncthreads();
-    float lr, li, bbr[16], bbi[16]; ssm_params(p, l, g, lane, lr, li, bbr, bbi);
-    float pr = lr, pi = li;
-#pragma unroll
-    for (int q = 0; q < 6; ++q) { const float nr = pr * pr - pi * pi, ni = 2.f * pr * pi; pr = nr; pi = ni; }
-    float sr = 0.f, si = 0.f;
-    { const v2f* se = (const v2f*)Send + (size_t)((b * 32 + g) * 32) * 64 + lane;
-      for (int c = 0; c < chunk; ++c) { const v2f e = se[(size_t)c * 64]; const float nr = pr * sr - pi * si + e.x, ni = pr * si + pi * sr + e.y; sr = nr; si = ni; } }
-    const size_t row0 = (size_t)b * SEQ + chunk * 64;
-    const v4u* up = (const v4u*)(P + (row0 + lane) * PCOLS + g * 16);
-    const v4u u0 = up[0], u1 = up[1]; const unsigned ur[8] = {u0.x, u0.y, u0.z, u0.w, u1.x, u1.y, u1.z, u1.w};
-    const int pp = lane & 15, tq = lane >> 4; const float dsk = p->in[10][l * 512 + g * 16 + pp];
+    for (int rbk = 0; rbk < 2; ++rbk) {
+        v4u a[32]; const LAS unsigned char* ub = Ub + rbk * 16 * 2064;
+#pragma unroll
+        for (int j = 0; j < 32; ++j) a[j] = *(const LAS v4u*)(ub + j * 64);
 #pragma unroll 1
-    for (int sub = 0; sub < 4; ++sub) {
-#pragma unroll 1
-        for (int tt = 0; tt < 16; ++tt) { float br_, bi_; SSM_BU(sub * 16 + tt, br_, bi_); const float nr = lr * sr - li * si + br_, ni = lr * si + li * sr + bi_; sr = nr; si = ni; Sr[tt * 65 + lane] = sr; Si[tt * 65 + lane] = si; }
-        LDS_WAIT(); __builtin_amdgcn_wave_barrier();
-        float y[4] = {0.f, 0.f, 0.f, 0.f};
-#pragma unroll 4
-        for (int n = 0; n < 64; ++n) { const float cr = Cr[pp * 65 + n], ci = Ci[pp * 65 + n];
-#pragma unroll
-            for (int i = 0; i < 4; ++i) { y[i] = fmaf(cr, Sr[(tq * 4 + i) * 65 + n], y[i]); y[i] = fmaf(-ci, Si[(tq * 4 + i) * 65 + n], y[i]); } }
-#pragma unroll
-        for (int i = 0; i < 4; ++i) { const size_t row = row0 + sub * 16 + tq * 4 + i; const float uv = bf1(P + row * PCOLS + g * 16 + pp);
-            Z[row * 512 + g * 16 + pp] = (bf16)f2bf(gelu_tanh(y[i] + dsk * uv)); }
-        LDS_WAIT(); __builtin_amdgcn_wave_barrier();
+        for (int i = 0; i < 8; ++i) { const int tau = wave + 8 * i;
+            acc = (pg8::f32x4){0.f, 0.f, 0.f, 0.f};
+            v4u w2c[4];
+#pragma unroll
+            for (int j = 0; j < 4; ++j) w2c[j] = *(const v4u*)(W2t + (size_t)(tau * 16 + fr) * 128 + 8 * fq + 32 * j);
+#pragma unroll
+            for (int j = 0; j < 32; ++j) if (2 * j <= tau) { int dl = tau - 2 * j - (fq >> 1); const bool ok = dl >= 0; dl = ok ? dl : 0;
+                v4u kf = *(const LAS v4u*)(KmL + (((dl * 2 + (fq & 1)) * 16 + fr) * 8) * 2); if (!ok) kf = (v4u){0u, 0u, 0u, 0u};
+                acc = __builtin_amdgcn_mfma_f32_16x16x32_bf16(as_bf8(kf), as_bf8(a[j]), acc, 0, 0, 0); }
+#pragma unroll
+            for (int j = 0; j < 4; ++j) { const v4u cfj = *(const LAS v4u*)(Cb + (rbk * 16 + fr) * 272 + (32 * j + 8 * fq) * 2);
+                acc = __builtin_amdgcn_mfma_f32_16x16x32_bf16(as_bf8(w2c[j]), as_bf8(cfj), acc, 0, 0, 0); }
+            const size_t row = (size_t)b * SEQ + (size_t)(rbk * 16 + fr) * 64 + tau;
+            const v2u uu = *(const LAS v2u*)(UL + (rbk * 16 + fr) * 2064 + tau * 32 + 8 * fq);
+            const float z0 = gelu_tanh(acc[0] + dsk.x * bflo(uu.x)), z1 = gelu_tanh(acc[1] + dsk.y * bfhi(uu.x)), z2 = gelu_tanh(acc[2] + dsk.z * bflo(uu.y)), z3 = gelu_tanh(acc[3] + dsk.w * bfhi(uu.y));
+            *(v2u*)(Z + row * 512 + g * 16 + 4 * fq) = (v2u){pk2(z0, z1), pk2(z2, z3)}; }
     }
     __syncthreads();
 }
 
 __device__ __forceinline__ void pool_job(int job, int tid, const bf16* P, bf16* pooled) {
-    const int b = job >> 6, t0 = (job & 63) * 32, c = tid, w = 2 << (c >> 7);
+    const int b = job >> 6, t0 = (job & 63) * 32, c = tid, wsel = c >> 7;
     const bf16* U = P + (size_t)b * SEQ * PCOLS + 512 + c;
-    float sum = 0.f;
-    for (int tt = t0 - w + 1; tt < t0; ++tt) if (tt >= 0) sum += bf1(U + (size_t)tt * PCOLS);
-    for (int t = t0; t < t0 + 32; ++t) {
-        const float ut = bf1(U + (size_t)t * PCOLS); sum += ut;
+    float u[47];
+#pragma unroll
+    for (int i = 0; i < 47; ++i) { const int tt = t0 - 15 + i; u[i] = (tt >= 0) ? bf1(U + (size_t)tt * PCOLS) : 0.f; }
+    const int w = 2 << wsel;
+#pragma unroll
+    for (int i = 0; i < 32; ++i) { const int t = t0 + i;
+        const float s2 = u[i + 15] + u[i + 14];
+        const float s4 = s2 + (u[i + 13] + u[i + 12]);
+        const float s8 = s4 + ((u[i + 11] + u[i + 10]) + (u[i + 9] + u[i + 8]));
+        const float s16 = s8 + (((u[i + 7] + u[i + 6]) + (u[i + 5] + u[i + 4])) + ((u[i + 3] + u[i + 2]) + (u[i + 1] + u[i])));
+        const float sum = wsel == 0 ? s2 : (wsel == 1 ? s4 : (wsel == 2 ? s8 : s16));
         const int cnt = (t + 1 < w) ? (t + 1) : w;
-        pooled[((size_t)b * SEQ + t) * 512 + c] = (bf16)f2bf(sum / (float)cnt - ut);
-        const int tl = t - w + 1; if (tl >= 0) sum -= bf1(U + (size_t)tl * PCOLS);
-    }
+        pooled[((size_t)b * SEQ + t) * 512 + c] = (bf16)f2bf(sum / (float)cnt - u[i + 15]); }
 }
 
 __device__ __forceinline__ void conv_job(KP p, int l, int job, int tid, int wave, int lane, const bf16* P, bf16* ys, LAS unsigned char* lds) {
@@ -442,42 +482,63 @@
 }
 
 __device__ __forceinline__ void gmlp_job(KP p, int l, int job, int tid, int wave, int lane, const bf16* P, bf16* ys, LAS unsigned char* lds) {
-    const int h = job & 3; const size_t row0 = (size_t)(job >> 2) * 128;
-    LAS float* vn = (LAS float*)lds;
-    for (int tt = 0; tt < 16; ++tt) { const int s = wave * 16 + tt;
-        const v4u raw = *(const v4u*)(P + (row0 + s) * PCOLS + 2560 + 8 * lane);
-        float x[8] = {bflo(raw.x), bfhi(raw.x), bflo(raw.y), bfhi(raw.y), bflo(raw.z), bfhi(raw.z), bflo(raw.w), bfhi(raw.w)};
-        float sm = 0.f;
-#pragma unroll
-        for (int i = 0; i < 8; ++i) { x[i] = gelu_tanh(x[i]); sm += x[i]; }
-        const float mu = wave_sum(sm, lane) * (1.f / 512.f); float s2 = 0.f;
-#pragma unroll
-        for (int i = 0; i < 8; ++i) { x[i] -= mu; s2 += x[i] * x[i]; }
-        const float rstd = rsqrtf(wave_sum(s2, lane) * (1.f / 512.f) + EPS);
+    const int h = job & 3; const size_t row0 = (size_t)(job >> 2) * 128; const int fr = lane & 15, fq = lane >> 4;
+    LAS unsigned char* vT = lds;
+#pragma unroll 1
+    for (int bt = 0; bt < 2; ++bt) { const int s0 = wave * 16 + bt * 8;
+        v4u raw[8];
+#pragma unroll
+        for (int q = 0; q < 8; ++q) raw[q] = *(const v4u*)(P + (row0 + s0 + q) * PCOLS + 2560 + 8 * lane);
+        float x[8][8], sm[8];
+#pragma unroll
+        for (int q = 0; q < 8; ++q) { x[q][0] = bflo(raw[q].x); x[q][1] = bfhi(raw[q].x); x[q][2] = bflo(raw[q].y); x[q][3] = bfhi(raw[q].y); x[q][4] = bflo(raw[q].z); x[q][5] = bfhi(raw[q].z); x[q][6] = bflo(raw[q].w); x[q][7] = bfhi(raw[q].w);
+            float a = 0.f;
+#pragma unroll
+            for (int i = 0; i < 8; ++i) { x[q][i] = gelu_tanh(x[q][i]); a += x[q][i]; }
+            sm[q] = a; }
+#pragma unroll
+        for (int o = 1; o < 64; o <<= 1) {
+#pragma unroll
+            for (int q = 0; q < 8; ++q) sm[q] += __builtin_bit_cast(float, __builtin_amdgcn_ds_bpermute((lane ^ o) << 2, __builtin_bit_cast(int, sm[q]))); }
+#pragma unroll
+        for (int q = 0; q < 8; ++q) { const float mu = sm[q] * (1.f / 512.f); float a = 0.f;
+#pragma unroll
+            for (int i = 0; i < 8; ++i) { x[q][i] -= mu; a += x[q][i] * x[q][i]; }
+            sm[q] = a; }
+#pragma unroll
+        for (int o = 1; o < 64; o <<= 1) {
+#pragma unroll
+            for (int q = 0; q < 8; ++q) sm[q] += __builtin_bit_cast(float, __builtin_amdgcn_ds_bpermute((lane ^ o) << 2, __builtin_bit_cast(int, sm[q]))); }
         if ((lane >> 4) == h) { const float* lg = p->in[18] + l * 512 + 8 * lane; const float* lb = p->in[19] + l * 512 + 8 * lane;
-            v4f o0, o1;
-#pragma unroll
-            for (int i = 0; i < 4; ++i) { o0[i] = x[i] * rstd * lg[i] + lb[i]; o1[i] = x[4 + i] * rstd * lg[4 + i] + lb[4 + i]; }
-            *(LAS v4f*)(vn + s * 128 + 8 * (lane & 15)) = o0; *(LAS v4f*)(vn + s * 128 + 8 * (lane & 15) + 4) = o1; } }
-    __syncthreads();
-    const int d = tid & 127, tg = __builtin_amdgcn_readfirstlane(tid >> 7);
-    const float* Wsh = p->in[20] + (size_t)(l * 4 + h) * 128 * 128; const float* bs = p->in[21] + (l * 4 + h) * 128;
-#pragma unroll 1
-    for (int jj = 0; jj < 8; ++jj) {
-        float acc[4] = {0.f, 0.f, 0.f, 0.f};
-        const int tb = jj * 16 + tg, smax = tb + 12;
-        for (int s4 = 0; s4 <= (smax >> 2); ++s4) { const int s = 4 * s4;
-            const float v0 = vn[(s + 0) * 128 + d], v1 = vn[(s + 1) * 128 + d], v2 = vn[(s + 2) * 128 + d], v3 = vn[(s + 3) * 128 + d];
-#pragma unroll
-            for (int i = 0; i < 4; ++i) { const int t = tb + 4 * i; const v4f w = *(const v4f*)(Wsh + t * 128 + s);
-                const float w0 = (s + 0 <= t) ? w.x : 0.f, w1 = (s + 1 <= t) ? w.y : 0.f, w2 = (s + 2 <= t) ? w.z : 0.f, w3 = (s + 3 <= t) ? w.w : 0.f;
-                acc[i] += (w0 * v0 + w1 * v1) + (w2 * v2 + w3 * v3); } }
-#pragma unroll
-        for (int i = 0; i < 4; ++i) { const int t = tb + 4 * i; const float uu = gelu_tanh(bf1(P + (row0 + t) * PCOLS + 2048 + h * 128 + d));
-            ys[(row0 + t) * DM + 1536 + h * 128 + d] = (bf16)f2bf(uu * (acc[i] + bs[t])); } }
-    __syncthreads();
-}
-
+#pragma unroll
+            for (int i = 0; i < 8; ++i) { const float gi = lg[i], bi = lb[i]; const int d = 8 * (lane & 15) + i;
+#pragma unroll
+                for (int q = 0; q < 8; q += 2) { const float r0 = rsqrtf(sm[q] * (1.f / 512.f) + EPS), r1 = rsqrtf(sm[q + 1] * (1.f / 512.f) + EPS);
+                    *(LAS unsigned*)(vT + d * 272 + (s0 + q) * 2) = pk2(x[q][i] * r0 * gi + bi, x[q + 1][i] * r1 * gi + bi); } } }
+    }
+    __syncthreads();
+    const int t = 16 * wave + fr, nks = (wave >> 1) + 1;
+    const float* Wsh = p->in[20] + (size_t)(l * 4 + h) * 128 * 128 + (size_t)t * 128; const float bias = p->in[21][(l * 4 + h) * 128 + t];
+    v4u af[4];
+#pragma unroll
+    for (int j = 0; j < 4; ++j) { af[j] = (v4u){0u, 0u, 0u, 0u};
+        if (j < nks) { const int sb = 32 * j + 8 * fq; const v4f w0 = *(const v4f*)(Wsh + sb), w1 = *(const v4f*)(Wsh + sb + 4);
+            float wv[8] = {w0.x, w0.y, w0.z, w0.w, w1.x, w1.y, w1.z, w1.w};
+#pragma unroll
+            for (int i = 0; i < 8; ++i) wv[i] = __uint_as_float(__float_as_uint(wv[i]) & ~(unsigned)((t - sb - i) >> 31));
+            af[j] = (v4u){pk2(wv[0], wv[1]), pk2(wv[2], wv[3]), pk2(wv[4], wv[5]), pk2(wv[6], wv[7])}; } }
+    v2u uu[8];
+#pragma unroll
+    for (int cb = 0; cb < 8; ++cb) uu[cb] = *(const v2u*)(P + (row0 + t) * PCOLS + 2048 + h * 128 + 16 * cb + 4 * fq);
+#pragma unroll
+    for (int cb = 0; cb < 8; ++cb) { pg8::f32x4 acc = (pg8::f32x4){0.f, 0.f, 0.f, 0.f};
+#pragma unroll
+        for (int j = 0; j < 4; ++j) if (j < nks) { const v4u bfr = *(const LAS v4u*)(vT + (16 * cb + fr) * 272 + (32 * j + 8 * fq) * 2);
+            acc = __builtin_amdgcn_mfma_f32_16x16x32_bf16(as_bf8(bfr), as_bf8(af[j]), acc, 0, 0, 0); }
+        const float o0 = gelu_tanh(bflo(uu[cb].x)) * (acc[0] + bias), o1 = gelu_tanh(bfhi(uu[cb].x)) * (acc[1] + bias), o2 = gelu_tanh(bflo(uu[cb].y)) * (acc[2] + bias), o3 = gelu_tanh(bfhi(uu[cb].y)) * (acc[3] + bias);
+        *(v2u*)(ys + (row0 + t) * DM + 1536 + h * 128 + 16 * cb + 4 * fq) = (v2u){pk2(o0, o1), pk2(o2, o3)}; }
+    __syncthreads();
+}
 
 #define XB_TMO      128
 #define XB_XCNT(j)  (256  + 64 * (j))
@@ -536,6 +597,9 @@
 #ifndef PHMASK
 #define PHMASK 0xFFFFFFFFu
 #endif
+#ifndef JOBMASK
+#define JOBMASK 0xFu
+#endif
 #ifndef PHREP
 #define PHREP 0u
 #endif
@@ -565,6 +629,8 @@
             if (r < I_SQ) { transpose_item(p->in[22] + (size_t)l * DM * DM, DM, DM, (bf16*)(ws + WS_WBR + l * L_WSQ), scr, r, lane, 0); continue; } r -= I_SQ;
             transpose_item(p->in[11] + (size_t)l * 512 * 1024, 512, 1024, (bf16*)(ws + WS_WGLU + l * L_WGLU), scr, r, lane, 1);
         }
+        __syncthreads();
+        for (int j = G - 1 - bid; j < DEPTH * 32; j += G) ssm_tables_job(p, j >> 5, j & 31, tid, ws, lds);
         for (int i = bid * NTHREADS + tid; i < DEPTH * 512 * 256; i += G * NTHREADS) { const int l = i / (512 * 256), r = i % (512 * 256), n = r >> 8, kk = r & 255, g = n >> 7, d = n & 127, cc = kk - 128 * (g & 1);
             const float v = (cc >= 0 && cc < 128) ? p->in[12][((size_t)(l * 4 + g) * 128 + cc) * 128 + d] : 0.f;
             ((bf16*)(ws + WS_WPOOL + l * L_WPOOL))[r] = (bf16)f2bf(v); }
@@ -582,15 +648,12 @@
         GRID_BAR();
         if (PHMASK & (1u << 2)) { PH_BEGIN();
           const bf16* Pb = (const bf16*)(ws + WS_P); bf16* YS = (bf16*)(ws + WS_YS);
-          for (int j0 = bid; j0 < (256 + 512 + 512 + 256) * NREP(2); j0 += G) { const int j = j0 % (256 + 512 + 512 + 256);
-            if (j < 256) gmlp_job(p, l, j, tid, wave, lane, Pb, YS, lds);
-            else if (j < 768) ssm_pass1_job(p, l, j - 256, wave, lane, Pb, (float*)(ws + WS_SEND));
-            else if (j < 1280) conv_job(p, l, j - 768, tid, wave, lane, Pb, YS, lds);
-            else pool_job(j - 1280, tid, Pb, (bf16*)(ws + WS_POOLED));
+          for (int j0 = bid; j0 < (128 + 256 + 512 + 256) * NREP(2); j0 += G) { const int j = j0 % (128 + 256 + 512 + 256);
+            if (j < 128) { if (JOBMASK & 1u) ssm_seq_job(p, l, j, tid, wave, lane, Pb, (bf16*)(ws + WS_Z), ws, lds); }
+            else if (j < 384) { if (JOBMASK & 2u) gmlp_job(p, l, j - 128, tid, wave, lane, Pb, YS, lds); }
+            else if (j < 896) { if (JOBMASK & 4u) conv_job(p, l, j - 384, tid, wave, lane, Pb, YS, lds); }
+            else { if (JOBMASK & 8u) pool_job(j - 896, tid, Pb, (bf16*)(ws + WS_POOLED)); }
           } }
-        GRID_BAR();
-        if (PHMASK & (1u << 3)) { PH_BEGIN();
-          for (int j0 = bid; j0 < 512 * NREP(3); j0 += G) ssm_pass2_job(p, l, j0 % 512, tid, wave, lane, (const bf16*)(ws + WS_P), (const float*)(ws + WS_SEND), (bf16*)(ws + WS_Z), lds); }
         GRID_BAR();
         if (PHMASK & (1u << 4)) { PH_BEGIN();
           const bool split = (G >= 192);
```

After: 2.550 ms. 12.1% less time.
